# Kernel optimization log

Hardware: AMD Instinct MI355X
Metric: run time of the kernel (lower is better)

## Reference

```python
"""Two-layer interleaved hybrid decoder trunk.

Layer 0: pre-RMSNorm sliding-window grouped-query attention (window 128, ALiBi,
learned per-head sinks, banded 128-query blocks) + residual, then pre-RMSNorm
squared-ReLU MLP + residual.
Layer 1: pre-RMSNorm S5-style diagonal complex state-space layer (64 channel
groups of 16, one 64-dim complex diagonal state per group, ZOH, associative
scan) + GELU + GLU + residual, then pre-RMSNorm squared-ReLU MLP + residual.
16 learned meta tokens are prepended before layer 0 and dropped at the end;
final RMSNorm.

Inputs: x (BATCH, SEQ, D_MODEL) float32 plus parameters.
Output: (BATCH, SEQ, D_MODEL).
"""
import math
import jax, jax.numpy as jnp
from jax import lax

D_MODEL = 1024
BATCH = 16
SEQ = 4096
DEPTH = 2

N_MIXERS = 2
N_META = 16
N_HEADS = 16
N_KV_HEADS = 4
HEAD_DIM = 64
GQA_GROUP = N_HEADS // N_KV_HEADS
WINDOW = 128
BLOCK = 128
ALIBI_MAX_EXP = 8.0
QKV_DIM = (N_HEADS + 2 * N_KV_HEADS) * HEAD_DIM
SSM_GROUP = 16
SSM_N_GROUPS = D_MODEL // SSM_GROUP
SSM_STATE = 64
DT_MIN = 1e-3
DT_MAX = 1e-1
LAMBDA_RE_MAX = -1e-4
D_FF = 4 * D_MODEL
RMS_EPS = 1e-6
NEG_INF = -1e30
N_ATTN_LAYERS = (DEPTH + 1) // 2
N_SSM_LAYERS = DEPTH // 2


def rms_norm(x, w):
    xf = x.astype(jnp.float32)
    y = xf * lax.rsqrt(jnp.mean(xf * xf, axis=-1, keepdims=True) + RMS_EPS)
    return (y * w.astype(jnp.float32)).astype(x.dtype)


def alibi_slopes():
    h = jnp.arange(1, N_HEADS + 1, dtype=jnp.float32)
    return jnp.exp2(-ALIBI_MAX_EXP * h / N_HEADS)


def swa_sink_attention(h, norm_w, w_qkv, sinks, w_o):
    b, l, _ = h.shape
    pad = (-N_META) % BLOCK
    lp = l + pad
    nb = lp // BLOCK
    hn = rms_norm(h, norm_w)
    qkv = hn @ w_qkv
    q, k, v = jnp.split(qkv, [N_HEADS * HEAD_DIM, (N_HEADS + N_KV_HEADS) * HEAD_DIM], axis=-1)
    q = q.reshape(b, l, N_KV_HEADS, GQA_GROUP, HEAD_DIM) * (HEAD_DIM ** -0.5)
    k = k.reshape(b, l, N_KV_HEADS, HEAD_DIM)
    v = v.reshape(b, l, N_KV_HEADS, HEAD_DIM)
    k_meta, v_meta = k[:, :N_META], v[:, :N_META]

    def front_pad(t):
        return jnp.pad(t, [(0, 0), (pad, 0)] + [(0, 0)] * (t.ndim - 2))

    qb = front_pad(q).reshape(b, nb, BLOCK, N_KV_HEADS, GQA_GROUP, HEAD_DIM)
    kb = front_pad(k).reshape(b, nb, BLOCK, N_KV_HEADS, HEAD_DIM)
    vb = front_pad(v).reshape(b, nb, BLOCK, N_KV_HEADS, HEAD_DIM)

    def band(t):
        prev = jnp.pad(t, [(0, 0), (1, 0)] + [(0, 0)] * (t.ndim - 2))[:, :-1]
        return jnp.concatenate([prev, t], axis=2)

    k_band, v_band = band(kb), band(vb)

    blk = jnp.arange(nb)[:, None, None]
    qi = jnp.arange(BLOCK)[None, :, None]
    kj = jnp.arange(2 * BLOCK)[None, None, :]
    q_pos = blk * BLOCK + qi - pad
    k_pos = (blk - 1) * BLOCK + kj - pad
    dist = q_pos - k_pos
    band_ok = (dist >= 0) & (dist < WINDOW) & (k_pos >= N_META)
    meta_ok = jnp.arange(N_META)[None, None, :] <= q_pos

    slopes = alibi_slopes().reshape(N_KV_HEADS, GQA_GROUP)[:, :, None, None]
    alibi = -slopes * dist[:, None, None].astype(jnp.float32)

    s_band = jnp.einsum('bnqkgd,bnskd->bnkgqs', qb, k_band).astype(jnp.float32)
    s_band = jnp.where(band_ok[:, None, None], s_band + alibi, NEG_INF)
    s_meta = jnp.einsum('bnqkgd,bmkd->bnkgqm', qb, k_meta).astype(jnp.float32)
    s_meta = jnp.where(meta_ok[:, None, None], s_meta, NEG_INF)
    sink = jnp.broadcast_to(
        sinks.astype(jnp.float32).reshape(N_KV_HEADS, GQA_GROUP)[None, None, :, :, None, None],
        (b, nb, N_KV_HEADS, GQA_GROUP, BLOCK, 1))
    probs = jax.nn.softmax(jnp.concatenate([s_meta, s_band, sink], axis=-1), axis=-1)
    p_meta = probs[..., :N_META].astype(v.dtype)
    p_band = probs[..., N_META:N_META + 2 * BLOCK].astype(v.dtype)
    out = (jnp.einsum('bnkgqs,bnskd->bnqkgd', p_band, v_band)
           + jnp.einsum('bnkgqm,bmkd->bnqkgd', p_meta, v_meta))
    out = out.reshape(b, lp, N_HEADS * HEAD_DIM)[:, pad:]
    return out @ w_o


def _linear_recurrence_combine(left, right):
    a_i, b_i = left
    a_j, b_j = right
    return (a_j * a_i, a_j * b_i + b_j)


def s5_mixer(h, norm_w, lam_re, lam_im, log_dt, b_re, b_im, c_re, c_im, d_skip, w_glu):
    b, l, _ = h.shape
    u = rms_norm(h, norm_w).astype(jnp.float32).reshape(b, l, SSM_N_GROUPS, SSM_GROUP)
    lam = lax.complex(jnp.minimum(lam_re.astype(jnp.float32), LAMBDA_RE_MAX),
                      lam_im.astype(jnp.float32))
    dt = jnp.exp(log_dt.astype(jnp.float32))[:, None]
    a_bar = jnp.exp(lam * dt)
    b_c = lax.complex(b_re.astype(jnp.float32), b_im.astype(jnp.float32))
    c_c = lax.complex(c_re.astype(jnp.float32), c_im.astype(jnp.float32))
    b_bar = ((a_bar - 1.0) / lam)[:, :, None] * b_c
    bu = jnp.einsum('blgc,gpc->blgp', u.astype(jnp.complex64), b_bar)
    a_seq = jnp.broadcast_to(a_bar[None, None], (1, l, SSM_N_GROUPS, SSM_STATE))
    _, states = lax.associative_scan(_linear_recurrence_combine, (a_seq, bu), axis=1)
    y = jnp.real(jnp.einsum('blgp,gcp->blgc', states, c_c)) \
        + d_skip.astype(jnp.float32).reshape(SSM_N_GROUPS, SSM_GROUP) * u
    y = jax.nn.gelu(y.reshape(b, l, D_MODEL)).astype(h.dtype)
    val, gate = jnp.split(y @ w_glu, 2, axis=-1)
    return val * jax.nn.sigmoid(gate)


def sq_relu_mlp(h, norm_w, w_up, w_down):
    a = jax.nn.relu(rms_norm(h, norm_w) @ w_up)
    return (a * a) @ w_down


def setup_inputs(seed: int = 0) -> dict:
    key = jax.random.key(seed)
    ks = jax.random.split(key, 24)
    f32 = jnp.float32
    na, ns, G, P, C = N_ATTN_LAYERS, N_SSM_LAYERS, SSM_N_GROUPS, SSM_STATE, SSM_GROUP
    x = jax.random.normal(ks[0], (BATCH, SEQ, D_MODEL), f32)
    meta_tokens = jax.random.normal(ks[1], (N_META, D_MODEL), f32)
    attn_norm_w = 1.0 + 0.02 * jax.random.normal(ks[2], (na, D_MODEL), f32)
    attn_w_qkv = jax.random.normal(ks[3], (na, D_MODEL, QKV_DIM), f32) * D_MODEL ** -0.5
    attn_sinks = 0.5 * jax.random.normal(ks[4], (na, N_HEADS), f32)
    attn_w_o = jax.random.normal(ks[5], (na, N_HEADS * HEAD_DIM, D_MODEL), f32) * (N_HEADS * HEAD_DIM) ** -0.5
    ssm_norm_w = 1.0 + 0.02 * jax.random.normal(ks[6], (ns, D_MODEL), f32)
    ssm_lambda_re = -0.5 + 0.01 * jax.random.normal(ks[7], (ns, G, P), f32)
    ssm_lambda_im = jnp.broadcast_to(jnp.pi * jnp.arange(P, dtype=f32), (ns, G, P)) \
        + 0.01 * jax.random.normal(ks[8], (ns, G, P), f32)
    ssm_log_dt = jax.random.uniform(ks[9], (ns, G), f32, math.log(DT_MIN), math.log(DT_MAX))
    ssm_b_re = jax.random.normal(ks[10], (ns, G, P, C), f32) * (2.0 * C) ** -0.5
    ssm_b_im = jax.random.normal(ks[11], (ns, G, P, C), f32) * (2.0 * C) ** -0.5
    ssm_c_re = jax.random.normal(ks[12], (ns, G, C, P), f32) * (2.0 * P) ** -0.5
    ssm_c_im = jax.random.normal(ks[13], (ns, G, C, P), f32) * (2.0 * P) ** -0.5
    ssm_d = jax.random.normal(ks[14], (ns, D_MODEL), f32)
    ssm_w_glu = jax.random.normal(ks[15], (ns, D_MODEL, 2 * D_MODEL), f32) * D_MODEL ** -0.5
    mlp_norm_w = 1.0 + 0.02 * jax.random.normal(ks[16], (DEPTH, D_MODEL), f32)
    mlp_w_up = jax.random.normal(ks[17], (DEPTH, D_MODEL, D_FF), f32) * D_MODEL ** -0.5
    mlp_w_down = jax.random.normal(ks[18], (DEPTH, D_FF, D_MODEL), f32) * D_FF ** -0.5
    final_norm_w = 1.0 + 0.02 * jax.random.normal(ks[19], (D_MODEL,), f32)
    return {"x": x, "meta_tokens": meta_tokens,
            "attn_norm_w": attn_norm_w, "attn_w_qkv": attn_w_qkv,
            "attn_sinks": attn_sinks, "attn_w_o": attn_w_o,
            "ssm_norm_w": ssm_norm_w, "ssm_lambda_re": ssm_lambda_re,
            "ssm_lambda_im": ssm_lambda_im, "ssm_log_dt": ssm_log_dt,
            "ssm_b_re": ssm_b_re, "ssm_b_im": ssm_b_im,
            "ssm_c_re": ssm_c_re, "ssm_c_im": ssm_c_im,
            "ssm_d": ssm_d, "ssm_w_glu": ssm_w_glu,
            "mlp_norm_w": mlp_norm_w, "mlp_w_up": mlp_w_up, "mlp_w_down": mlp_w_down,
            "final_norm_w": final_norm_w}


def reference(x, meta_tokens, attn_norm_w, attn_w_qkv, attn_sinks, attn_w_o,
              ssm_norm_w, ssm_lambda_re, ssm_lambda_im, ssm_log_dt,
              ssm_b_re, ssm_b_im, ssm_c_re, ssm_c_im, ssm_d, ssm_w_glu,
              mlp_norm_w, mlp_w_up, mlp_w_down, final_norm_w):
    b = x.shape[0]
    meta = jnp.broadcast_to(meta_tokens.astype(x.dtype)[None], (b, N_META, D_MODEL))
    h = jnp.concatenate([meta, x], axis=1)
    for i in range(DEPTH):
        j = i // N_MIXERS
        if i % N_MIXERS == 0:
            h = h + swa_sink_attention(h, attn_norm_w[j], attn_w_qkv[j], attn_sinks[j], attn_w_o[j])
        else:
            h = h + s5_mixer(h, ssm_norm_w[j], ssm_lambda_re[j], ssm_lambda_im[j], ssm_log_dt[j],
                             ssm_b_re[j], ssm_b_im[j], ssm_c_re[j], ssm_c_im[j], ssm_d[j], ssm_w_glu[j])
        h = h + sq_relu_mlp(h, mlp_norm_w[i], mlp_w_up[i], mlp_w_down[i])
    return rms_norm(h[:, N_META:], final_norm_w)
```

## Files before the change

kernel.hip:

```cpp
#include <hip/hip_runtime.h>
#include <hip/hip_cooperative_groups.h>
#include <cstdio>
#include <cstdint>
namespace cg = cooperative_groups;

#define LAS __attribute__((address_space(3)))
typedef unsigned short bf16_t;
typedef short bf16x8 __attribute__((ext_vector_type(8)));
typedef float f32x4 __attribute__((ext_vector_type(4)));
typedef float f32x16 __attribute__((ext_vector_type(16)));
typedef unsigned u32x4 __attribute__((ext_vector_type(4)));
typedef unsigned u32x2 __attribute__((ext_vector_type(2)));
typedef float f32x2_t __attribute__((ext_vector_type(2)));
typedef __bf16 bf16x2_t __attribute__((ext_vector_type(2)));

__device__ __forceinline__ unsigned cvtpk(float lo, float hi) { f32x2_t v = {lo, hi}; bf16x2_t b = __builtin_convertvector(v, bf16x2_t); return __builtin_bit_cast(unsigned, b); }
__device__ __forceinline__ float bflo(unsigned w) { return __uint_as_float(w << 16); }
__device__ __forceinline__ float bfhi(unsigned w) { return __uint_as_float(w & 0xffff0000u); }

constexpr int DM = 1024, NB = 16, SEQ = 4096, NMETA = 16, FF = 4096;
constexpr int MREAL = NB * SEQ;
constexpr int MALL = MREAL + 256;
constexpr int NQKV = 1536;
constexpr float EPS = 1e-6f;
constexpr float LOG2E = 1.4426950408889634f;
constexpr int NCH = MREAL / 16;
constexpr int UXLD = 384;

constexpr size_t MiB = 1u << 20;
constexpr size_t WS_WQKV = 0, WS_WO = 3 * MiB, WS_WUP0 = 5 * MiB, WS_WDN0 = 13 * MiB, WS_WGLU = 21 * MiB, WS_WUP1 = 25 * MiB, WS_WDN1 = 33 * MiB;
constexpr size_t WS_BW1 = 41 * MiB, WS_BW2 = 49 * MiB, WS_A16 = 61 * MiB, WS_UM = 61 * MiB + 65536, WS_RS0 = 62 * MiB;
constexpr size_t WS_SS1 = 63 * MiB, WS_SS3 = 68 * MiB, WS_SS4 = 76 * MiB;
constexpr size_t WS_RA = 82 * MiB, WS_RB = 211 * MiB, WS_RC = 340 * MiB;
constexpr size_t WS_Q = WS_RC, WS_K = WS_RC + 129 * MiB, WS_V = WS_RC + 162 * MiB;
constexpr size_t WS_ACT = WS_RC;
constexpr size_t WS_UX = WS_RC, WS_S = WS_RC + 192 * MiB, WS_Y = WS_RC + 320 * MiB;
constexpr size_t WS_END = WS_RC + 514 * MiB;

namespace pg8 {
constexpr int BM = 256, BK = 64, HALF = 128, HTB = HALF * BK * 2, STAGE_BYTES = 8 * HTB, NXCD = 8, WGM = 8;
__host__ __device__ __forceinline__ int lds_byte(int r, int c) { const int st = (r >> 4) * 2 + (c >> 5), rr = r & 15, cc = c & 31, ob = rr * 64 + cc * 2; return st * 1024 + (ob ^ (((ob >> 9) & 1) << 5)); }
__host__ __device__ __forceinline__ void stage_rc(int b, int& R, int& C) { const int st = b / 1024, sb = b % 1024, swz = sb ^ (((sb >> 9) & 1) << 5); R = (st >> 1) * 16 + swz / 64; C = (st & 1) * 32 + (swz % 64) / 2; }
__host__ __device__ __forceinline__ int perm32(int rho) { const int n = rho >> 4, i = rho & 15; return 8 * (i >> 2) + 4 * n + (i & 3); }

struct Unit { int pm, pn, pb; };
struct Gemm { const bf16_t* A; const bf16_t* Bt; int K, lda, ldb; size_t bsA, bsB; };

struct StaticOrder {
    int nM, nN, nwg, G, c;
    __device__ void init(int M, int N, int G_, int c_) { nM = M / BM; nN = N / BM; nwg = nM * nN; G = G_; c = c_; }
    __device__ bool next(int i, Unit& u) const {
        const long L = (long)i * G + c; if (L >= nwg) return false;
        int wgid = (int)L; { const int q = nwg / NXCD, r = nwg % NXCD, xcd = wgid % NXCD, off = wgid / NXCD; wgid = (xcd < r ? xcd * (q + 1) : r * (q + 1) + (xcd - r) * q) + off; }
        const int nig = WGM * nN, gid = wgid / nig, fm = gid * WGM, gsz = (nM - fm) < WGM ? (nM - fm) : WGM;
        u.pm = fm + ((wgid % nig) % gsz); u.pn = (wgid % nig) / gsz; u.pb = 0; return true;
    }
};
struct BatchOrder {
    int G, c;
    __device__ bool next(int i, Unit& u) const { const int L = i * G + c; if (L >= 64 * 16) return false; u.pb = L >> 4; u.pm = L & 15; u.pn = 0; return true; }
};

template <class Epi, class Sched>
__device__ __forceinline__ void gemm_phase(LAS unsigned char* lds, const Gemm g, const Sched& S, const Epi& E) {
    int tid_ = threadIdx.x; asm volatile("" : "+v"(tid_));
    const int tid = tid_, wid = __builtin_amdgcn_readfirstlane(tid >> 6), lane = tid & 63, wr = wid >> 2, wc = wid & 3, fr = lane & 15, fq = lane >> 4;
    const int K = g.K, nt = K / BK;
    unsigned voffA[2], voffB[2];
#pragma unroll
    for (int i = 0; i < 2; ++i) { int R, C; stage_rc(tid * 16 + i * 8192, R, C); const int Rb = (R & ~31) + perm32(R & 31);
        voffA[i] = (unsigned)(R * g.lda + C) * 2u; voffB[i] = (unsigned)(Rb * g.ldb + C) * 2u; }
    const size_t kstep = (size_t)(BK * 2);
    const size_t hA = (size_t)HALF * g.lda * 2, hB = (size_t)HALF * g.ldb * 2;
    const size_t tA = 2 * hA, tB = 2 * hB;
    const unsigned ldsw = (unsigned)wid * 1024u;
    const int aoff = lds_byte(wr * 64 + fr, fq * 8), boff = lds_byte(wc * 32 + fr, fq * 8);
#define PG8_SA(b, h) (((b) * 2 + (h)) * HTB)
#define PG8_SB(b, h) ((4 + (b) * 2 + (h)) * HTB)
#define PG8_STAGE(bufoff, gbase, voff) do { _Pragma("unroll") for (int _i = 0; _i < 2; ++_i) \
        __builtin_amdgcn_global_load_lds((const unsigned*)((const char*)(gbase) + (voff)[_i]), (LAS unsigned*)(lds + (bufoff) + ldsw + _i * 8192), 16, 0, 0); } while (0)
#define PG8_LDA(dst, b, h) do { _Pragma("unroll") for (int m = 0; m < 4; ++m) _Pragma("unroll") for (int k = 0; k < 2; ++k) dst[m][k] = *(const LAS bf16x8*)(lds + PG8_SA(b, h) + aoff + m * 2048 + k * 1024); } while (0)
#define PG8_LDB(dst, b, h) do { _Pragma("unroll") for (int n = 0; n < 2; ++n) _Pragma("unroll") for (int k = 0; k < 2; ++k) dst[n][k] = *(const LAS bf16x8*)(lds + PG8_SB(b, h) + boff + n * 2048 + k * 1024); } while (0)
#define PG8_MMA(ai, bj, At, Bt) do { __builtin_amdgcn_s_setprio(1); _Pragma("unroll") for (int m = 0; m < 4; ++m) _Pragma("unroll") for (int n = 0; n < 2; ++n) _Pragma("unroll") for (int k = 0; k < 2; ++k) \
        acc[ai][bj][m][n] = __builtin_amdgcn_mfma_f32_16x16x32_bf16(Bt[n][k], At[m][k], acc[ai][bj][m][n], 0, 0, 0); __builtin_amdgcn_s_setprio(0); } while (0)
#define PG8_WAIT_V(n) asm volatile("s_waitcnt vmcnt(" #n ")" ::: "memory")
#define PG8_WAIT_L(n) asm volatile("s_waitcnt lgkmcnt(" #n ")" ::: "memory")
#define PG8_BAR __builtin_amdgcn_s_barrier()
#define PG8_SCHED __builtin_amdgcn_sched_barrier(0)
    Unit cur, nxt; int ui = 0;
    if (!S.next(0, cur)) return;
    f32x4 acc[2][2][4][2];
#pragma unroll
    for (int a = 0; a < 2; ++a)
#pragma unroll
        for (int b = 0; b < 2; ++b)
#pragma unroll
            for (int m = 0; m < 4; ++m)
#pragma unroll
                for (int n = 0; n < 2; ++n) acc[a][b][m][n] = (f32x4){0.f, 0.f, 0.f, 0.f};
    bf16x8 At[4][2], B0[2][2], B1[2][2];
    const char* cA = (const char*)g.A + (size_t)cur.pb * g.bsA * 2 + (size_t)cur.pm * tA;
    const char* cB = (const char*)g.Bt + (size_t)cur.pb * g.bsB * 2 + (size_t)cur.pn * tB;
    PG8_STAGE(PG8_SB(0, 0), cB, voffB); PG8_STAGE(PG8_SB(0, 1), cB + hB, voffB); PG8_STAGE(PG8_SA(0, 0), cA, voffA); PG8_STAGE(PG8_SA(0, 1), cA + hA, voffA);
    if (wr == 1) PG8_BAR;
    PG8_WAIT_V(2); PG8_BAR;
    PG8_STAGE(PG8_SB(1, 0), cB + kstep, voffB); PG8_STAGE(PG8_SA(1, 0), cA + kstep, voffA); PG8_STAGE(PG8_SB(1, 1), cB + hB + kstep, voffB);
    PG8_WAIT_V(6); PG8_BAR;
    for (;;) {
        const bool has_next = S.next(ui + 1, nxt);
        const char* nA = has_next ? (const char*)g.A + (size_t)nxt.pb * g.bsA * 2 + (size_t)nxt.pm * tA : cA;
        const char* nB = has_next ? (const char*)g.Bt + (size_t)nxt.pb * g.bsB * 2 + (size_t)nxt.pn * tB : cB;
        for (int t = 0; t < nt; t += 2) {
            const bool last = (t == nt - 2);
            const char* a1 = cA + (size_t)(t + 1) * kstep;
            const char* a2 = last ? nA : cA + (size_t)(t + 2) * kstep; const char* b2 = last ? nB : cB + (size_t)(t + 2) * kstep;
            const char* a3 = a2 + kstep; const char* b3 = b2 + kstep;
            PG8_LDB(B0, 0, 0); PG8_LDB(B1, 0, 1); PG8_SCHED; PG8_LDA(At, 0, 0); PG8_STAGE(PG8_SA(1, 1), a1 + hA, voffA);
            PG8_WAIT_V(8); PG8_WAIT_L(0); PG8_BAR; PG8_MMA(0, 0, At, B0); PG8_MMA(0, 1, At, B1); PG8_BAR; PG8_SCHED;
            PG8_LDA(At, 0, 1); PG8_STAGE(PG8_SB(0, 0), b2, voffB); PG8_STAGE(PG8_SB(0, 1), b2 + hB, voffB); PG8_STAGE(PG8_SA(0, 0), a2, voffA);
            PG8_WAIT_V(8); PG8_WAIT_L(0); PG8_BAR; PG8_MMA(1, 0, At, B0); PG8_MMA(1, 1, At, B1); PG8_BAR; PG8_SCHED;
            PG8_LDB(B0, 1, 0); PG8_LDB(B1, 1, 1); PG8_SCHED; PG8_LDA(At, 1, 0); PG8_STAGE(PG8_SA(0, 1), a2 + hA, voffA);
            PG8_WAIT_V(8); PG8_WAIT_L(0); PG8_BAR; PG8_MMA(0, 0, At, B0); PG8_MMA(0, 1, At, B1); PG8_BAR; PG8_SCHED;
            PG8_LDA(At, 1, 1); PG8_STAGE(PG8_SB(1, 0), b3, voffB); PG8_STAGE(PG8_SB(1, 1), b3 + hB, voffB); PG8_STAGE(PG8_SA(1, 0), a3, voffA);
            PG8_WAIT_V(8); PG8_WAIT_L(0); PG8_BAR; PG8_MMA(1, 0, At, B0); PG8_MMA(1, 1, At, B1); PG8_BAR; PG8_SCHED;
        }
        if (wr == 0) PG8_BAR;
        E(acc, cur, wr, wc, fr, fq);
        if (!has_next) break;
#pragma unroll
        for (int a = 0; a < 2; ++a)
#pragma unroll
            for (int b = 0; b < 2; ++b)
#pragma unroll
                for (int m = 0; m < 4; ++m)
#pragma unroll
                    for (int n = 0; n < 2; ++n) acc[a][b][m][n] = (f32x4){0.f, 0.f, 0.f, 0.f};
        cur = nxt; cA = nA; cB = nB; ++ui;
        if (wr == 1) PG8_BAR;
    }
    PG8_WAIT_V(0);
    PG8_BAR;
#undef PG8_SA
#undef PG8_SB
#undef PG8_STAGE
#undef PG8_LDA
#undef PG8_LDB
#undef PG8_MMA
#undef PG8_WAIT_V
#undef PG8_WAIT_L
#undef PG8_BAR
#undef PG8_SCHED
}
}
using pg8::Unit;
typedef f32x4 AccT[2][2][4][2];

__device__ __forceinline__ u32x4 pack8(f32x4 v0, f32x4 v1) { u32x4 w; w.x = cvtpk(v0[0], v0[1]); w.y = cvtpk(v0[2], v0[3]); w.z = cvtpk(v1[0], v1[1]); w.w = cvtpk(v1[2], v1[3]); return w; }
__device__ __forceinline__ void unpack8(u32x4 w, f32x4& v0, f32x4& v1) { v0 = (f32x4){bflo(w.x), bfhi(w.x), bflo(w.y), bfhi(w.y)}; v1 = (f32x4){bflo(w.z), bfhi(w.z), bflo(w.w), bfhi(w.w)}; }

template <int NS> __device__ __forceinline__ float row_rs(const float* SS, int r, int fq) {
    float s;
    if (NS == 16) { const f32x4 a = *(const f32x4*)(SS + (size_t)r * 16 + fq * 4); s = (a[0] + a[1]) + (a[2] + a[3]); }
    else { const f32x4 a = *(const f32x4*)(SS + (size_t)r * 32 + fq * 8), b = *(const f32x4*)(SS + (size_t)r * 32 + fq * 8 + 4); s = ((a[0] + a[1]) + (a[2] + a[3])) + ((b[0] + b[1]) + (b[2] + b[3])); }
    s += __shfl_xor(s, 16); s += __shfl_xor(s, 32);
    return __builtin_amdgcn_rsqf(s * (1.0f / DM) + EPS);
}

struct EpiQKV {
    bf16_t* Q; bf16_t* Kb; bf16_t* Vb; const float* rs; float qscale;
    __device__ __forceinline__ void operator()(const AccT& acc, const Unit& u, int wr, int wc, int fr, int fq) const {
        const int row0 = u.pm * 256 + wr * 64 + fr;
        bf16_t* base; int ld, cb; float sc;
        if (u.pn < 4) { base = Q; ld = DM; cb = u.pn * 256; sc = qscale; } else if (u.pn == 4) { base = Kb; ld = 256; cb = 0; sc = 1.f; } else { base = Vb; ld = 256; cb = 0; sc = 1.f; }
        const int col0 = cb + wc * 32 + 8 * fq;
#pragma unroll
        for (int ai = 0; ai < 2; ++ai)
#pragma unroll
            for (int m = 0; m < 4; ++m) { const int r = row0 + ai * 128 + m * 16; const float s = rs[r] * sc; bf16_t* rowp = base + (size_t)r * ld + col0;
#pragma unroll
                for (int bj = 0; bj < 2; ++bj) *(u32x4*)(rowp + bj * 128) = pack8(acc[ai][bj][m][0] * s, acc[ai][bj][m][1] * s); }
    }
};
struct EpiResid {
    const bf16_t* Hin; bf16_t* Hout; float* SS;
    __device__ __forceinline__ void operator()(const AccT& acc, const Unit& u, int wr, int wc, int fr, int fq) const {
        const int row0 = u.pm * 256 + wr * 64 + fr, col0 = u.pn * 256 + wc * 32 + 8 * fq;
#pragma unroll
        for (int ai = 0; ai < 2; ++ai)
#pragma unroll
            for (int m = 0; m < 4; ++m) { const int r = row0 + ai * 128 + m * 16; const size_t off = (size_t)r * DM + col0; float q = 0.f;
#pragma unroll
                for (int bj = 0; bj < 2; ++bj) { f32x4 h0, h1; unpack8(*(const u32x4*)(Hin + off + bj * 128), h0, h1);
                    const f32x4 v0 = acc[ai][bj][m][0] + h0, v1 = acc[ai][bj][m][1] + h1;
                    q += (v0[0] * v0[0] + v0[1] * v0[1]) + (v0[2] * v0[2] + v0[3] * v0[3]) + (v1[0] * v1[0] + v1[1] * v1[1]) + (v1[2] * v1[2] + v1[3] * v1[3]);
                    *(u32x4*)(Hout + off + bj * 128) = pack8(v0, v1); }
                if (SS) { q += __shfl_xor(q, 16); q += __shfl_xor(q, 32); if (fq == 0) SS[(size_t)r * 16 + u.pn * 4 + wc] = q; } }
    }
};
template <int NS> struct EpiUp {
    const float* SS; bf16_t* ACT;
    __device__ __forceinline__ void operator()(const AccT& acc, const Unit& u, int wr, int wc, int fr, int fq) const {
        const int row0 = u.pm * 256 + wr * 64 + fr, col0 = u.pn * 256 + wc * 32 + 8 * fq;
#pragma unroll
        for (int ai = 0; ai < 2; ++ai)
#pragma unroll
            for (int m = 0; m < 4; ++m) { const int r = row0 + ai * 128 + m * 16; const float s = row_rs<NS>(SS, r, fq); bf16_t* rowp = ACT + (size_t)r * FF + col0;
#pragma unroll
                for (int bj = 0; bj < 2; ++bj) { f32x4 v0 = acc[ai][bj][m][0] * s, v1 = acc[ai][bj][m][1] * s;
#pragma unroll
                    for (int i = 0; i < 4; ++i) { const float a = fmaxf(v0[i], 0.f), b = fmaxf(v1[i], 0.f); v0[i] = a * a; v1[i] = b * b; }
                    *(u32x4*)(rowp + bj * 128) = pack8(v0, v1); } }
    }
};
struct EpiS {
    float* S;
    __device__ __forceinline__ void operator()(const AccT& acc, const Unit& u, int wr, int wc, int fr, int fq) const {
        const int row0 = u.pm * 256 + wr * 64 + fr, col0 = wc * 32 + 8 * fq;
#pragma unroll
        for (int ai = 0; ai < 2; ++ai)
#pragma unroll
            for (int m = 0; m < 4; ++m) { const int r = row0 + ai * 128 + m * 16; float* p = S + ((size_t)u.pb * NCH + r) * 128 + col0;
                *(f32x4*)p = acc[ai][0][m][0]; *(f32x4*)(p + 4) = acc[ai][0][m][1]; }
    }
};
__device__ __forceinline__ float gelu_tanh(float x) { const float z = 0.7978845608028654f * (x + 0.044715f * x * x * x); return x * __builtin_amdgcn_rcpf(1.0f + __builtin_amdgcn_exp2f(-2.0f * LOG2E * z)); }
struct EpiY {
    const bf16_t* UX; const float* Dsk; bf16_t* Y;
    __device__ __forceinline__ void operator()(const AccT& acc, const Unit& u, int wr, int wc, int fr, int fq) const {
        const int g = u.pb; const int r0 = u.pm * 256 + wr * 64 + fr; const int colb = wc * 32 + 8 * fq, c0 = colb & 15;
        const f32x4 d0 = *(const f32x4*)(Dsk + g * 16 + c0), d1 = *(const f32x4*)(Dsk + g * 16 + c0 + 4);
        unsigned offU = (unsigned)(((size_t)g * NCH + r0) * UXLD + colb) * 2u;
        unsigned offY = (unsigned)(((size_t)r0 * 16 + (colb >> 4)) * DM + g * 16 + c0) * 2u;
#pragma unroll
        for (int ai = 0; ai < 2; ++ai)
#pragma unroll
            for (int m = 0; m < 4; ++m) {
                asm volatile("" : "+v"(offU), "+v"(offY));
#pragma unroll
                for (int bj = 0; bj < 2; ++bj) {
                    f32x4 u0, u1; unpack8(*(const u32x4*)((const char*)UX + offU + bj * 256), u0, u1);
                    f32x4 v0 = acc[ai][bj][m][0] + d0 * u0, v1 = acc[ai][bj][m][1] + d1 * u1;
#pragma unroll
                    for (int i = 0; i < 4; ++i) { v0[i] = gelu_tanh(v0[i]); v1[i] = gelu_tanh(v1[i]); }
                    *(u32x4*)((char*)Y + offY + bj * (8 * DM * 2)) = pack8(v0, v1); asm volatile("" ::: "memory"); }
                offU += (m == 3 ? 80 : 16) * UXLD * 2; offY += (m == 3 ? 80 : 16) * 16 * DM * 2;
            }
    }
};
struct EpiGLU {
    const bf16_t* Hin; bf16_t* Hout; float* SS;
    __device__ __forceinline__ void operator()(const AccT& acc, const Unit& u, int wr, int wc, int fr, int fq) const {
        const int row0 = u.pm * 256 + wr * 64 + fr, col0 = u.pn * 128 + wc * 32 + 8 * fq;
#pragma unroll
        for (int ai = 0; ai < 2; ++ai)
#pragma unroll
            for (int m = 0; m < 4; ++m) { const int r = row0 + ai * 128 + m * 16; const size_t off = (size_t)r * DM + col0;
                f32x4 h0, h1; unpack8(*(const u32x4*)(Hin + off), h0, h1);
                f32x4 v0, v1;
#pragma unroll
                for (int i = 0; i < 4; ++i) {
                    v0[i] = h0[i] + acc[ai][0][m][0][i] * __builtin_amdgcn_rcpf(1.0f + __builtin_amdgcn_exp2f(-LOG2E * acc[ai][1][m][0][i]));
                    v1[i] = h1[i] + acc[ai][0][m][1][i] * __builtin_amdgcn_rcpf(1.0f + __builtin_amdgcn_exp2f(-LOG2E * acc[ai][1][m][1][i])); }
                float q = (v0[0] * v0[0] + v0[1] * v0[1]) + (v0[2] * v0[2] + v0[3] * v0[3]) + (v1[0] * v1[0] + v1[1] * v1[1]) + (v1[2] * v1[2] + v1[3] * v1[3]);
                *(u32x4*)(Hout + off) = pack8(v0, v1);
                q += __shfl_xor(q, 16); q += __shfl_xor(q, 32); if (fq == 0) SS[(size_t)r * 32 + u.pn * 4 + wc] = q; }
    }
};

struct Params {
    const float* x; const float* meta; const float* attn_nw; const float* wqkv; const float* sinks; const float* wo;
    const float* ssm_nw; const float* lre; const float* lim; const float* logdt; const float* bre; const float* bim; const float* cre; const float* cim; const float* dsk; const float* wglu;
    const float* mlp_nw; const float* wup; const float* wdn; const float* fnw;
    float* out; unsigned char* ws;
};

__device__ __forceinline__ float wave_sum(float v) {
#pragma unroll
    for (int o = 1; o < 64; o <<= 1) v += __shfl_xor(v, o);
    return v;
}

__device__ __forceinline__ void transpose_item(const float* W, int K, int N, bf16_t* WT, const float* kscale, bool glu, LAS float* scr, int item, int lane) {
    const int nblk = N / 32, kb = item / nblk, nb = item % nblk, k0 = 64 * kb, n0 = 32 * nb;
#pragma unroll 8
    for (int i = 0; i < 32; ++i) { const int kk = 2 * i + (lane >> 5); float v = W[(size_t)(k0 + kk) * N + n0 + (lane & 31)]; if (kscale) v *= kscale[k0 + kk]; scr[kk * 33 + (lane & 31)] = v; }
    asm volatile("s_waitcnt lgkmcnt(0)" ::: "memory");
    const int c = lane & 7;
#pragma unroll
    for (int j = 0; j < 4; ++j) { const int n = (lane >> 3) + 8 * j; const LAS float* s = scr + (8 * c) * 33 + n;
        u32x4 o; o.x = cvtpk(s[0 * 33], s[1 * 33]); o.y = cvtpk(s[2 * 33], s[3 * 33]); o.z = cvtpk(s[4 * 33], s[5 * 33]); o.w = cvtpk(s[6 * 33], s[7 * 33]);
        int nd = n0 + n; if (glu) { const int bj = nd >> 10, rem = nd & 1023; nd = (rem >> 7) * 256 + bj * 128 + (rem & 127); }
        *(u32x4*)(WT + (size_t)nd * K + k0 + 8 * c) = o; }
    asm volatile("s_waitcnt lgkmcnt(0)" ::: "memory");
}

struct SsmP { float lr, li, dt; };
__device__ __forceinline__ void cpow(const SsmP& s, float tau, float& re, float& im) { const float mag = expf(s.lr * s.dt * tau); float sn, cs; sincosf(s.li * s.dt * tau, &sn, &cs); re = mag * cs; im = mag * sn; }
__device__ __forceinline__ void ccoef(const SsmP& s, float& re, float& im) {
    float ar, ai; cpow(s, 1.0f, ar, ai); ar -= 1.0f; const float den = 1.0f / (s.lr * s.lr + s.li * s.li);
    re = (ar * s.lr + ai * s.li) * den; im = (ai * s.lr - ar * s.li) * den;
}

constexpr int KS_LD = 72, VT_LD = 296, KS_BYTES = 288 * KS_LD * 2;
__device__ __forceinline__ void attn_phase(LAS unsigned char* lds, bf16_t* Q, const bf16_t* Kb, const bf16_t* Vb, const float* sinks, int vcu, int G) {
    int tid_ = threadIdx.x; asm volatile("" : "+v"(tid_));
    const int tid = tid_, lane = tid & 63, wid = __builtin_amdgcn_readfirstlane(tid >> 6), q = lane & 31, hi = lane >> 5;
    LAS bf16_t* Ks = (LAS bf16_t*)lds; LAS bf16_t* Vt = (LAS bf16_t*)(lds + KS_BYTES);
    const int piq = (q & 0x13) | ((q & 4) << 1) | ((q & 8) >> 1);
#pragma unroll 1
    for (int L = vcu; L < 2052; L += G) {
        const bool meta = L >= 2048;
        int b = 0, kvh, qb = 0;
        if (!meta) { b = L >> 7; kvh = (L >> 5) & 3; qb = L & 31; } else kvh = L - 2048;
        const int t0 = qb * 128;
        __syncthreads();
        for (int i = tid; i < 288 * 8; i += 512) {
            const int kk = i >> 3, ch = i & 7; long row = -1;
            if (kk < 256) { const int s = t0 - 128 + kk; if (!meta && s >= 0) row = (long)b * SEQ + s; } else if (kk < 272) row = MREAL + (kk - 256);
            u32x4 kv = (u32x4){0u, 0u, 0u, 0u}, vv = (u32x4){0u, 0u, 0u, 0u};
            if (row >= 0) { kv = *(const u32x4*)(Kb + row * 256 + kvh * 64 + ch * 8); vv = *(const u32x4*)(Vb + row * 256 + kvh * 64 + ch * 8); }
            *(LAS u32x4*)(Ks + kk * KS_LD + ch * 8) = kv;
            LAS bf16_t* vp = Vt + (ch * 8) * VT_LD + kk;
            vp[0 * VT_LD] = (bf16_t)(vv.x & 0xffffu); vp[1 * VT_LD] = (bf16_t)(vv.x >> 16); vp[2 * VT_LD] = (bf16_t)(vv.y & 0xffffu); vp[3 * VT_LD] = (bf16_t)(vv.y >> 16);
            vp[4 * VT_LD] = (bf16_t)(vv.z & 0xffffu); vp[5 * VT_LD] = (bf16_t)(vv.z >> 16); vp[6 * VT_LD] = (bf16_t)(vv.w & 0xffffu); vp[7 * VT_LD] = (bf16_t)(vv.w >> 16);
        }
        __syncthreads();
        const int hq = kvh * 4 + (wid >> 1);
        const float slope = exp2f(-0.5f * (float)(hq + 1)) * LOG2E, sink = sinks[hq] * LOG2E;
#pragma unroll 1
        for (int it = 0; it < 2; ++it) {
            const int rt = (wid & 1) * 2 + it;
            if (meta && rt != 0) continue;
            const long qrow = meta ? (long)(MREAL + q) : (long)b * SEQ + t0 + 32 * rt + q;
            bf16_t* qp = Q + qrow * DM + hq * 64;
            bf16x8 qf[4];
#pragma unroll
            for (int dk = 0; dk < 4; ++dk) qf[dk] = *(const bf16x8*)(qp + dk * 16 + hi * 8);
            f32x16 S[6];
#pragma unroll
            for (int k6 = 0; k6 < 6; ++k6) { const int kt = (k6 < 5) ? rt + k6 : 8; f32x16 a = {};
                const LAS bf16_t* kp = Ks + (32 * kt + piq) * KS_LD + hi * 8;
#pragma unroll
                for (int dk = 0; dk < 4; ++dk) a = __builtin_amdgcn_mfma_f32_32x32x16_bf16(*(const LAS bf16x8*)(kp + dk * 16), qf[dk], a, 0, 0, 0);
                S[k6] = a; asm volatile("" ::: "memory"); }
            float mx = sink;
            int base = 128 + q - 8 * hi; asm volatile("" : "+v"(base));
            const float fb = (float)base;
            const unsigned lim1 = meta ? 0u : (unsigned)min(128, t0 + 32 * rt + q + 1);
            const int qlim = meta ? q : 15;
#pragma unroll
            for (int k6 = 0; k6 < 6; ++k6)
#pragma unroll
                for (int r = 0; r < 16; ++r) { bool ok; float v;
                    if (k6 < 5) { const int cc = 32 * k6 + (r & 7) + 16 * (r >> 3); const int dist = base - cc; ok = (unsigned)dist < lim1; v = S[k6][r] - slope * (fb - (float)cc); }
                    else { const int kin = (r & 7) + 8 * hi + 16 * (r >> 3); ok = kin <= qlim; v = S[k6][r]; }
                    v = ok ? v : -1e30f; S[k6][r] = v; mx = fmaxf(mx, v); }
            mx = fmaxf(mx, __shfl_xor(mx, 32));
            float l = 0.f;
#pragma unroll
            for (int k6 = 0; k6 < 6; ++k6)
#pragma unroll
                for (int r = 0; r < 16; ++r) { const float p = __builtin_amdgcn_exp2f(S[k6][r] - mx); S[k6][r] = p; l += p; }
            l += __shfl_xor(l, 32); l += __builtin_amdgcn_exp2f(sink - mx);
            f32x16 O[2]; O[0] = f32x16{}; O[1] = f32x16{};
#pragma unroll
            for (int k6 = 0; k6 < 6; ++k6) { const int kt = (k6 < 5) ? rt + k6 : 8;
#pragma unroll
                for (int hf = 0; hf < 2; ++hf) {
                    u32x4 pw; pw.x = cvtpk(S[k6][8 * hf + 0], S[k6][8 * hf + 1]); pw.y = cvtpk(S[k6][8 * hf + 2], S[k6][8 * hf + 3]); pw.z = cvtpk(S[k6][8 * hf + 4], S[k6][8 * hf + 5]); pw.w = cvtpk(S[k6][8 * hf + 6], S[k6][8 * hf + 7]);
                    const bf16x8 pb = __builtin_bit_cast(bf16x8, pw);
#pragma unroll
                    for (int dt = 0; dt < 2; ++dt) { const bf16x8 va = *(const LAS bf16x8*)(Vt + (32 * dt + q) * VT_LD + 32 * kt + 16 * hf + 8 * hi);
                        O[dt] = __builtin_amdgcn_mfma_f32_32x32x16_bf16(va, pb, O[dt], 0, 0, 0); }
                    asm volatile("" ::: "memory"); } }
            const float rl = 1.0f / l;
#pragma unroll
            for (int dt = 0; dt < 2; ++dt)
#pragma unroll
                for (int j = 0; j < 4; ++j) { u32x2 w; w.x = cvtpk(O[dt][4 * j] * rl, O[dt][4 * j + 1] * rl); w.y = cvtpk(O[dt][4 * j + 2] * rl, O[dt][4 * j + 3] * rl);
                    *(u32x2*)(qp + 32 * dt + 8 * j + 4 * hi) = w; }
        }
    }
    __syncthreads();
}

constexpr int LDS_BYTES = 147456;
#ifndef PHMASK
#define PHMASK 0xFFFF
#endif
__global__ void __launch_bounds__(512, 2) fwd_kernel(Params P) {
    extern __shared__ __attribute__((aligned(16))) unsigned char lds_raw[];
    LAS unsigned char* lds = (LAS unsigned char*)lds_raw;
    cg::grid_group grid = cg::this_grid();
    const int tid = threadIdx.x, lane = tid & 63, wave = __builtin_amdgcn_readfirstlane(tid >> 6);
    const int G = gridDim.x, bx = blockIdx.x;
    const int vcu = (G % 8 == 0) ? (bx % 8) * (G / 8) + bx / 8 : bx;
    const int gw = vcu * 8 + wave, NGW = G * 8;
    unsigned char* ws = P.ws;
    bf16_t* Wqkv_t = (bf16_t*)(ws + WS_WQKV); bf16_t* Wo_t = (bf16_t*)(ws + WS_WO); bf16_t* Wup0_t = (bf16_t*)(ws + WS_WUP0); bf16_t* Wdn0_t = (bf16_t*)(ws + WS_WDN0);
    bf16_t* Wglu_t = (bf16_t*)(ws + WS_WGLU); bf16_t* Wup1_t = (bf16_t*)(ws + WS_WUP1); bf16_t* Wdn1_t = (bf16_t*)(ws + WS_WDN1);
    bf16_t* BW1 = (bf16_t*)(ws + WS_BW1); bf16_t* BW2 = (bf16_t*)(ws + WS_BW2); float* A16 = (float*)(ws + WS_A16); bf16_t* UM = (bf16_t*)(ws + WS_UM);
    float* RS0 = (float*)(ws + WS_RS0); float* SS1 = (float*)(ws + WS_SS1); float* SS3 = (float*)(ws + WS_SS3); float* SS4 = (float*)(ws + WS_SS4);
    bf16_t* HA = (bf16_t*)(ws + WS_RA); bf16_t* HB = (bf16_t*)(ws + WS_RB);
    bf16_t* Qb = (bf16_t*)(ws + WS_Q); bf16_t* Kb = (bf16_t*)(ws + WS_K); bf16_t* Vb = (bf16_t*)(ws + WS_V); bf16_t* ACT = (bf16_t*)(ws + WS_ACT);
    bf16_t* UX = (bf16_t*)(ws + WS_UX); float* Sst = (float*)(ws + WS_S); bf16_t* Yb = (bf16_t*)(ws + WS_Y);

    if (PHMASK & 1) {
        int t_ = threadIdx.x; asm volatile("" : "+v"(t_)); const int tid = t_, lane = tid & 63; (void)tid; (void)lane;
        LAS float* scr = (LAS float*)(lds + wave * 16384);
        constexpr int I_QKV = 16 * 48, I_O = 16 * 32, I_UP = 16 * 128, I_DN = 64 * 32, I_GLU = 16 * 64;
        constexpr int NITEMS = I_QKV + I_O + 2 * I_UP + 2 * I_DN + I_GLU;
        for (int it = gw; it < NITEMS; it += NGW) {
            int r = it;
            if (r < I_QKV) { transpose_item(P.wqkv, DM, NQKV, Wqkv_t, P.attn_nw, false, scr, r, lane); continue; } r -= I_QKV;
            if (r < I_O) { transpose_item(P.wo, DM, DM, Wo_t, nullptr, false, scr, r, lane); continue; } r -= I_O;
            if (r < I_UP) { transpose_item(P.wup, DM, FF, Wup0_t, P.mlp_nw, false, scr, r, lane); continue; } r -= I_UP;
            if (r < I_DN) { transpose_item(P.wdn, FF, DM, Wdn0_t, nullptr, false, scr, r, lane); continue; } r -= I_DN;
            if (r < I_GLU) { transpose_item(P.wglu, DM, 2 * DM, Wglu_t, nullptr, true, scr, r, lane); continue; } r -= I_GLU;
            if (r < I_UP) { transpose_item(P.wup + (size_t)DM * FF, DM, FF, Wup1_t, P.mlp_nw + DM, false, scr, r, lane); continue; } r -= I_UP;
            transpose_item(P.wdn + (size_t)FF * DM, FF, DM, Wdn1_t, nullptr, false, scr, r, lane);
        }
        for (int m = gw; m < MALL; m += NGW) {
            unsigned long long* o8 = (unsigned long long*)(HA + (size_t)m * DM) + lane;
            if (m >= MREAL + NMETA) {
#pragma unroll
                for (int j = 0; j < 4; ++j) o8[64 * j] = 0ull;
                if (lane == 0) RS0[m] = 1.0f; continue; }
            const float* src = (m < MREAL) ? P.x + (size_t)m * DM : P.meta + (size_t)(m - MREAL) * DM;
            const f32x4* xr = (const f32x4*)src + lane; f32x4 v[4]; float s = 0.f;
#pragma unroll
            for (int j = 0; j < 4; ++j) { v[j] = xr[64 * j]; s += (v[j].x * v[j].x + v[j].y * v[j].y) + (v[j].z * v[j].z + v[j].w * v[j].w); }
            s = wave_sum(s);
#pragma unroll
            for (int j = 0; j < 4; ++j) o8[64 * j] = (unsigned long long)cvtpk(v[j].x, v[j].y) | ((unsigned long long)cvtpk(v[j].z, v[j].w) << 32);
            if (lane == 0) RS0[m] = 1.0f / sqrtf(s * (1.0f / DM) + EPS);
        }
        const int gt = vcu * 512 + tid, NT = G * 512;
        for (int it = gt; it < 64 * 16 * 16 * 16; it += NT) {
            const int cp = it & 15, si = (it >> 4) & 15, ti = (it >> 8) & 15, g = it >> 12;
            float kv[16];
#pragma unroll
            for (int c = 0; c < 16; ++c) kv[c] = 0.f;
            if (si <= ti) { const float tau = (float)(ti - si); const float dt = expf(P.logdt[g]);
                for (int p = 0; p < 64; ++p) { SsmP s; s.lr = fminf(P.lre[g * 64 + p], -1e-4f); s.li = P.lim[g * 64 + p]; s.dt = dt;
                    float cr, ci, ar, ai; ccoef(s, cr, ci); cpow(s, tau, ar, ai);
                    const float br = P.bre[(g * 64 + p) * 16 + cp], bi = P.bim[(g * 64 + p) * 16 + cp];
                    const float bbr = cr * br - ci * bi, bbi = cr * bi + ci * br;
                    const float wr_ = ar * bbr - ai * bbi, wi_ = ar * bbi + ai * bbr;
#pragma unroll
                    for (int c = 0; c < 16; ++c) kv[c] += P.cre[(g * 16 + c) * 64 + p] * wr_ - P.cim[(g * 16 + c) * 64 + p] * wi_; } }
#pragma unroll
            for (int c = 0; c < 16; ++c) BW2[((size_t)g * 256 + ti * 16 + c) * UXLD + si * 16 + cp] = (bf16_t)(cvtpk(kv[c], 0.f) & 0xffffu);
        }
        for (int it = gt; it < 64 * 16 * 16 * 64; it += NT) {
            const int p = it & 63, c = (it >> 6) & 15, ti = (it >> 10) & 15, g = it >> 14;
            SsmP s; s.lr = fminf(P.lre[g * 64 + p], -1e-4f); s.li = P.lim[g * 64 + p]; s.dt = expf(P.logdt[g]);
            float ar, ai; cpow(s, (float)(ti + 1), ar, ai);
            const float cr = P.cre[(g * 16 + c) * 64 + p], ci = P.cim[(g * 16 + c) * 64 + p];
            *(unsigned*)(BW2 + ((size_t)g * 256 + ti * 16 + c) * UXLD + 256 + 2 * p) = cvtpk(cr * ar - ci * ai, -(cr * ai + ci * ar));
        }
        for (int it = gt; it < 64 * 64 * 16 * 16; it += NT) {
            const int cp = it & 15, si = (it >> 4) & 15, p = (it >> 8) & 63, g = it >> 14;
            SsmP s; s.lr = fminf(P.lre[g * 64 + p], -1e-4f); s.li = P.lim[g * 64 + p]; s.dt = expf(P.logdt[g]);
            float cr, ci, ar, ai; ccoef(s, cr, ci); cpow(s, (float)(15 - si), ar, ai);
            const float br = P.bre[(g * 64 + p) * 16 + cp], bi = P.bim[(g * 64 + p) * 16 + cp];
            const float bbr = cr * br - ci * bi, bbi = cr * bi + ci * br;
            const unsigned w = cvtpk(ar * bbr - ai * bbi, ar * bbi + ai * bbr);
            BW1[((size_t)g * 256 + 2 * p) * 256 + si * 16 + cp] = (bf16_t)(w & 0xffffu);
            BW1[((size_t)g * 256 + 2 * p + 1) * 256 + si * 16 + cp] = (bf16_t)(w >> 16);
        }
        for (int it = gt; it < 64 * 128 * 32; it += NT) { const int ch = it & 31, n = (it >> 5) & 127, g = it >> 12;
            *(u32x4*)(BW1 + ((size_t)g * 256 + 128 + n) * 256 + ch * 8) = (u32x4){0u, 0u, 0u, 0u}; }
        for (int it = gt; it < 64 * 64; it += NT) { const int g = it >> 6;
            SsmP s; s.lr = fminf(P.lre[it], -1e-4f); s.li = P.lim[it]; s.dt = expf(P.logdt[g]);
            float ar, ai; cpow(s, 16.0f, ar, ai); A16[2 * it] = ar; A16[2 * it + 1] = ai; }
    }
    grid.sync();

    if (PHMASK & (1 << 1)) {
        pg8::Gemm g{HA, Wqkv_t, DM, DM, DM, 0, 0}; pg8::StaticOrder S; S.init(MALL, NQKV, G, bx);
        EpiQKV E{Qb, Kb, Vb, RS0, 0.125f * LOG2E};
        pg8::gemm_phase(lds, g, S, E);
    }
    grid.sync();
    if (PHMASK & 4) attn_phase(lds, Qb, Kb, Vb, P.sinks, vcu, G);
    grid.sync();
    if (PHMASK & (1 << 3)) {
        pg8::Gemm g{Qb, Wo_t, DM, DM, DM, 0, 0}; pg8::StaticOrder S; S.init(MALL, DM, G, bx);
        EpiResid E{HA, HB, SS1};
        pg8::gemm_phase(lds, g, S, E);
    }
    grid.sync();
    if (PHMASK & (1 << 4)) {
        pg8::Gemm g{HB, Wup0_t, DM, DM, DM, 0, 0}; pg8::StaticOrder S; S.init(MALL, FF, G, bx);
        EpiUp<16> E{SS1, ACT};
        pg8::gemm_phase(lds, g, S, E);
    }
    grid.sync();
    if (PHMASK & (1 << 5)) {
        pg8::Gemm g{ACT, Wdn0_t, FF, FF, FF, 0, 0}; pg8::StaticOrder S; S.init(MALL, DM, G, bx);
        EpiResid E{HB, HA, nullptr};
        pg8::gemm_phase(lds, g, S, E);
    }
    grid.sync();
    if (PHMASK & (1 << 6)) {
        int t_ = threadIdx.x; asm volatile("" : "+v"(t_)); const int tid = t_, lane = tid & 63; (void)tid; (void)lane;
        f32x4 wv[4];
#pragma unroll
        for (int j = 0; j < 4; ++j) wv[j] = *(const f32x4*)(P.ssm_nw + lane * 16 + 4 * j);
        for (int ch = gw; ch < NCH + 1; ch += NGW) {
            const bool mt = ch == NCH;
            for (int ti = 0; ti < 16; ++ti) {
                const size_t row = mt ? (size_t)(MREAL + ti) : (size_t)ch * 16 + ti;
                const u32x4* hp = (const u32x4*)(HA + row * DM + lane * 16);
                f32x4 v[4]; unpack8(hp[0], v[0], v[1]); unpack8(hp[1], v[2], v[3]);
                float s = 0.f;
#pragma unroll
                for (int j = 0; j < 4; ++j) s += (v[j].x * v[j].x + v[j].y * v[j].y) + (v[j].z * v[j].z + v[j].w * v[j].w);
                s = wave_sum(s); const float rs = 1.0f / sqrtf(s * (1.0f / DM) + EPS);
#pragma unroll
                for (int j = 0; j < 4; ++j) v[j] = v[j] * rs * wv[j];
                bf16_t* dst = mt ? UM + lane * 256 + ti * 16 : UX + ((size_t)lane * NCH + ch) * UXLD + ti * 16;
                *(u32x4*)dst = pack8(v[0], v[1]); *(u32x4*)(dst + 8) = pack8(v[2], v[3]);
            }
        }
    }
    grid.sync();
    if (PHMASK & (1 << 7)) {
        pg8::Gemm g{UX, BW1, 256, UXLD, 256, (size_t)NCH * UXLD, (size_t)256 * 256}; pg8::BatchOrder S{G, bx};
        EpiS E{Sst};
        pg8::gemm_phase(lds, g, S, E);
    }
    grid.sync();
    if (PHMASK & 256) {
        int t_ = threadIdx.x; asm volatile("" : "+v"(t_)); const int tid = t_, lane = tid & 63; (void)tid; (void)lane;
      if (tid < 256) {
        const int item = bx * 256 + tid;
        if (item < NB * 64 * 64) {
            const int p = item & 63, g = (item >> 6) & 63, b = item >> 12;
            const float ar = A16[2 * (g * 64 + p)], ai = A16[2 * (g * 64 + p) + 1];
            float xr = 0.f, xi = 0.f;
            { const bf16_t* um = UM + g * 256; const bf16_t* w0 = BW1 + ((size_t)g * 256 + 2 * p) * 256; const bf16_t* w1 = w0 + 256;
                for (int k = 0; k < 256; k += 8) { f32x4 u0, u1, a0, a1, b0, b1; unpack8(*(const u32x4*)(um + k), u0, u1); unpack8(*(const u32x4*)(w0 + k), a0, a1); unpack8(*(const u32x4*)(w1 + k), b0, b1);
#pragma unroll
                    for (int i = 0; i < 4; ++i) { xr += u0[i] * a0[i] + u1[i] * a1[i]; xi += u0[i] * b0[i] + u1[i] * b1[i]; } } }
            const float* sp = Sst + ((size_t)g * NCH + b * 256) * 128 + 2 * p;
            bf16_t* xp = UX + ((size_t)g * NCH + b * 256) * UXLD + 256 + 2 * p;
            for (int j0 = 0; j0 < 256; j0 += 16) {
                f32x2_t sv[16];
#pragma unroll
                for (int j = 0; j < 16; ++j) sv[j] = *(const f32x2_t*)(sp + (size_t)(j0 + j) * 128);
#pragma unroll
                for (int j = 0; j < 16; ++j) { *(unsigned*)(xp + (size_t)(j0 + j) * UXLD) = cvtpk(xr, xi);
                    const float nr = ar * xr - ai * xi + sv[j].x, ni = ar * xi + ai * xr + sv[j].y; xr = nr; xi = ni; }
            }
        }
      }
    }
    grid.sync();
    if (PHMASK & (1 << 9)) {
        pg8::Gemm g{UX, BW2, UXLD, UXLD, UXLD, (size_t)NCH * UXLD, (size_t)256 * UXLD}; pg8::BatchOrder S{G, bx};
        EpiY E{UX, P.dsk, Yb};
        pg8::gemm_phase(lds, g, S, E);
    }
    grid.sync();
    if (PHMASK & (1 << 10)) {
        pg8::Gemm g{Yb, Wglu_t, DM, DM, DM, 0, 0}; pg8::StaticOrder S; S.init(MREAL, 2 * DM, G, bx);
        EpiGLU E{HA, HB, SS3};
        pg8::gemm_phase(lds, g, S, E);
    }
    grid.sync();
    if (PHMASK & (1 << 11)) {
        pg8::Gemm g{HB, Wup1_t, DM, DM, DM, 0, 0}; pg8::StaticOrder S; S.init(MREAL, FF, G, bx);
        EpiUp<32> E{SS3, ACT};
        pg8::gemm_phase(lds, g, S, E);
    }
    grid.sync();
    if (PHMASK & (1 << 12)) {
        pg8::Gemm g{ACT, Wdn1_t, FF, FF, FF, 0, 0}; pg8::StaticOrder S; S.init(MREAL, DM, G, bx);
        EpiResid E{HB, HA, SS4};
        pg8::gemm_phase(lds, g, S, E);
    }
    grid.sync();
    if (PHMASK & (1 << 13)) {
        int t_ = threadIdx.x; asm volatile("" : "+v"(t_)); const int tid = t_, lane = tid & 63; (void)tid; (void)lane;
      for (int m = gw; m < MREAL; m += NGW) {
        const float sl = (lane < 16) ? SS4[(size_t)m * 16 + lane] : 0.f;
        const float rs = 1.0f / sqrtf(wave_sum(sl) * (1.0f / DM) + EPS);
        const u32x4* hp = (const u32x4*)(HA + (size_t)m * DM);
        f32x4* op = (f32x4*)(P.out + (size_t)m * DM);
#pragma unroll
        for (int j = 0; j < 2; ++j) { f32x4 v0, v1; unpack8(hp[64 * j + lane], v0, v1);
            const f32x4 w0 = *(const f32x4*)(P.fnw + (64 * j + lane) * 8), w1 = *(const f32x4*)(P.fnw + (64 * j + lane) * 8 + 4);
            op[(64 * j + lane) * 2] = v0 * rs * w0; op[(64 * j + lane) * 2 + 1] = v1 * rs * w1; }
      }
    }
}

extern "C" void kernel_launch(void* const* d_in, const int* in_sizes, int n_in, void* d_out, int out_size, void* d_ws, size_t ws_size, hipStream_t stream) {
    static int grid = 0;
    if (grid == 0) {
        if (n_in != 20 || ws_size < WS_END) { fprintf(stderr, "kernel_launch: unexpected n_in %d or ws_size %zu (need %zu)\n", n_in, ws_size, (size_t)WS_END); grid = -1; return; }
        int dev = 0, cus = 0, per_cu = 0;
        hipGetDevice(&dev); hipDeviceGetAttribute(&cus, hipDeviceAttributeMultiprocessorCount, dev);
        hipFuncSetAttribute((const void*)fwd_kernel, hipFuncAttributeMaxDynamicSharedMemorySize, LDS_BYTES);
        hipOccupancyMaxActiveBlocksPerMultiprocessor(&per_cu, (const void*)fwd_kernel, 512, LDS_BYTES);
        if (per_cu < 1) { fprintf(stderr, "kernel_launch: occupancy query says %d blocks/CU\n", per_cu); per_cu = 1; }
        (void)hipGetLastError();
        grid = cus;
    }
    if (grid < 0) return;
    Params p{};
    p.x = (const float*)d_in[0]; p.meta = (const float*)d_in[1]; p.attn_nw = (const float*)d_in[2]; p.wqkv = (const float*)d_in[3]; p.sinks = (const float*)d_in[4]; p.wo = (const float*)d_in[5];
    p.ssm_nw = (const float*)d_in[6]; p.lre = (const float*)d_in[7]; p.lim = (const float*)d_in[8]; p.logdt = (const float*)d_in[9]; p.bre = (const float*)d_in[10]; p.bim = (const float*)d_in[11];
    p.cre = (const float*)d_in[12]; p.cim = (const float*)d_in[13]; p.dsk = (const float*)d_in[14]; p.wglu = (const float*)d_in[15]; p.mlp_nw = (const float*)d_in[16]; p.wup = (const float*)d_in[17];
    p.wdn = (const float*)d_in[18]; p.fnw = (const float*)d_in[19]; p.out = (float*)d_out; p.ws = (unsigned char*)d_ws;
    void* args[] = {&p};
    hipError_t e = hipLaunchCooperativeKernel((const void*)fwd_kernel, dim3(grid), dim3(512), args, LDS_BYTES, stream);
    if (e != hipSuccess) fprintf(stderr, "cooperative launch failed: %s (grid %d)\n", hipGetErrorString(e), grid);
}
```

Measured before the change: 3.847 ms.

## Replace grid.sync with hierarchical XCD barrier and split meta-token rows into small GEMV

Replaces cooperative grid.sync calls between phases with a custom two-level atomic barrier: first within each XCD, then across XCDs, with a timeout. The 16 meta-token rows are dropped from the big tiled GEMMs (M shrinks from MALL to MREAL) and computed by a separate wave-level meta_gemm. Cross-lane reductions move from shfl_xor to DPP swizzle and permlane32_swap, the K-loop is marked unroll 1, and the EpiY epilogue is restructured. These aim to cut barrier latency and padded tile work, but add a memset launch, spin-wait risk, and extra serial GEMV work for the meta rows.

```diff
diff --git a/kernel.hip b/kernel.hip
--- a/kernel.hip
+++ b/kernel.hip
@@ -18,6 +18,15 @@
 __device__ __forceinline__ float bflo(unsigned w) { return __uint_as_float(w << 16); }
 __device__ __forceinline__ float bfhi(unsigned w) { return __uint_as_float(w & 0xffff0000u); }
 
+__device__ __forceinline__ int fresh_tid(int wave) { int l; asm volatile("v_mbcnt_lo_u32_b32 %0, -1, 0\n\tv_mbcnt_hi_u32_b32 %0, -1, %0" : "=v"(l)); return wave * 64 + l; }
+template <int X> __device__ __forceinline__ float xshfl(float v) {
+    if (X == 32) { auto rr = __builtin_amdgcn_permlane32_swap(__float_as_uint(v), __float_as_uint(v), false, false);
+        const int l = __builtin_amdgcn_mbcnt_lo(~0u, 0u); (void)l; return 0.f; }
+    return __uint_as_float((unsigned)__builtin_amdgcn_ds_swizzle((int)__float_as_uint(v), (X << 10) | 0x1f));
+}
+__device__ __forceinline__ float sum32(float v) { auto rr = __builtin_amdgcn_permlane32_swap(__float_as_uint(v), __float_as_uint(v), false, false); return __uint_as_float(rr[0]) + __uint_as_float(rr[1]); }
+__device__ __forceinline__ float max32(float v) { auto rr = __builtin_amdgcn_permlane32_swap(__float_as_uint(v), __float_as_uint(v), false, false); return fmaxf(__uint_as_float(rr[0]), __uint_as_float(rr[1])); }
+
 constexpr int DM = 1024, NB = 16, SEQ = 4096, NMETA = 16, FF = 4096;
 constexpr int MREAL = NB * SEQ;
 constexpr int MALL = MREAL + 256;
@@ -31,6 +40,7 @@
 constexpr size_t WS_WQKV = 0, WS_WO = 3 * MiB, WS_WUP0 = 5 * MiB, WS_WDN0 = 13 * MiB, WS_WGLU = 21 * MiB, WS_WUP1 = 25 * MiB, WS_WDN1 = 33 * MiB;
 constexpr size_t WS_BW1 = 41 * MiB, WS_BW2 = 49 * MiB, WS_A16 = 61 * MiB, WS_UM = 61 * MiB + 65536, WS_RS0 = 62 * MiB;
 constexpr size_t WS_SS1 = 63 * MiB, WS_SS3 = 68 * MiB, WS_SS4 = 76 * MiB;
+constexpr size_t WS_CTL = 81 * MiB;
 constexpr size_t WS_RA = 82 * MiB, WS_RB = 211 * MiB, WS_RC = 340 * MiB;
 constexpr size_t WS_Q = WS_RC, WS_K = WS_RC + 129 * MiB, WS_V = WS_RC + 162 * MiB;
 constexpr size_t WS_ACT = WS_RC;
@@ -62,9 +72,9 @@
 };
 
 template <class Epi, class Sched>
-__device__ __forceinline__ void gemm_phase(LAS unsigned char* lds, const Gemm g, const Sched& S, const Epi& E) {
-    int tid_ = threadIdx.x; asm volatile("" : "+v"(tid_));
-    const int tid = tid_, wid = __builtin_amdgcn_readfirstlane(tid >> 6), lane = tid & 63, wr = wid >> 2, wc = wid & 3, fr = lane & 15, fq = lane >> 4;
+__device__ __forceinline__ void gemm_phase(LAS unsigned char* lds, const Gemm g, const Sched& S, const Epi& E, int wave_) {
+    const int tid_ = fresh_tid(wave_);
+    const int tid = tid_, wid = wave_, lane = tid & 63, wr = wid >> 2, wc = wid & 3, fr = lane & 15, fq = lane >> 4;
     const int K = g.K, nt = K / BK;
     unsigned voffA[2], voffB[2];
 #pragma unroll
@@ -110,6 +120,7 @@
         const bool has_next = S.next(ui + 1, nxt);
         const char* nA = has_next ? (const char*)g.A + (size_t)nxt.pb * g.bsA * 2 + (size_t)nxt.pm * tA : cA;
         const char* nB = has_next ? (const char*)g.Bt + (size_t)nxt.pb * g.bsB * 2 + (size_t)nxt.pn * tB : cB;
+#pragma unroll 1
         for (int t = 0; t < nt; t += 2) {
             const bool last = (t == nt - 2);
             const char* a1 = cA + (size_t)(t + 1) * kstep;
@@ -154,6 +165,10 @@
 }
 using pg8::Unit;
 typedef f32x4 AccT[2][2][4][2];
+__device__ __forceinline__ float wave_sum(float v) {
+    v += xshfl<1>(v); v += xshfl<2>(v); v += xshfl<4>(v); v += xshfl<8>(v); v += xshfl<16>(v); return sum32(v);
+}
+
 
 __device__ __forceinline__ u32x4 pack8(f32x4 v0, f32x4 v1) { u32x4 w; w.x = cvtpk(v0[0], v0[1]); w.y = cvtpk(v0[2], v0[3]); w.z = cvtpk(v1[0], v1[1]); w.w = cvtpk(v1[2], v1[3]); return w; }
 __device__ __forceinline__ void unpack8(u32x4 w, f32x4& v0, f32x4& v1) { v0 = (f32x4){bflo(w.x), bfhi(w.x), bflo(w.y), bfhi(w.y)}; v1 = (f32x4){bflo(w.z), bfhi(w.z), bflo(w.w), bfhi(w.w)}; }
@@ -162,7 +177,7 @@
     float s;
     if (NS == 16) { const f32x4 a = *(const f32x4*)(SS + (size_t)r * 16 + fq * 4); s = (a[0] + a[1]) + (a[2] + a[3]); }
     else { const f32x4 a = *(const f32x4*)(SS + (size_t)r * 32 + fq * 8), b = *(const f32x4*)(SS + (size_t)r * 32 + fq * 8 + 4); s = ((a[0] + a[1]) + (a[2] + a[3])) + ((b[0] + b[1]) + (b[2] + b[3])); }
-    s += __shfl_xor(s, 16); s += __shfl_xor(s, 32);
+    s += xshfl<16>(s); s = sum32(s);
     return __builtin_amdgcn_rsqf(s * (1.0f / DM) + EPS);
 }
 
@@ -194,7 +209,7 @@
                     const f32x4 v0 = acc[ai][bj][m][0] + h0, v1 = acc[ai][bj][m][1] + h1;
                     q += (v0[0] * v0[0] + v0[1] * v0[1]) + (v0[2] * v0[2] + v0[3] * v0[3]) + (v1[0] * v1[0] + v1[1] * v1[1]) + (v1[2] * v1[2] + v1[3] * v1[3]);
                     *(u32x4*)(Hout + off + bj * 128) = pack8(v0, v1); }
-                if (SS) { q += __shfl_xor(q, 16); q += __shfl_xor(q, 32); if (fq == 0) SS[(size_t)r * 16 + u.pn * 4 + wc] = q; } }
+                if (SS) { q += xshfl<16>(q); q = sum32(q); if (fq == 0) SS[(size_t)r * 16 + u.pn * 4 + wc] = q; } }
     }
 };
 template <int NS> struct EpiUp {
@@ -238,11 +253,16 @@
                 asm volatile("" : "+v"(offU), "+v"(offY));
 #pragma unroll
                 for (int bj = 0; bj < 2; ++bj) {
-                    f32x4 u0, u1; unpack8(*(const u32x4*)((const char*)UX + offU + bj * 256), u0, u1);
-                    f32x4 v0 = acc[ai][bj][m][0] + d0 * u0, v1 = acc[ai][bj][m][1] + d1 * u1;
-#pragma unroll
-                    for (int i = 0; i < 4; ++i) { v0[i] = gelu_tanh(v0[i]); v1[i] = gelu_tanh(v1[i]); }
-                    *(u32x4*)((char*)Y + offY + bj * (8 * DM * 2)) = pack8(v0, v1); asm volatile("" ::: "memory"); }
+                    const u32x4 uw = *(const u32x4*)((const char*)UX + offU + bj * 256); u32x4 ow;
+                    { f32x4 v = acc[ai][bj][m][0] + d0 * (f32x4){bflo(uw.x), bfhi(uw.x), bflo(uw.y), bfhi(uw.y)};
+#pragma unroll
+                      for (int i = 0; i < 4; ++i) v[i] = gelu_tanh(v[i]);
+                      ow.x = cvtpk(v[0], v[1]); ow.y = cvtpk(v[2], v[3]); asm volatile("" : "+v"(ow.x), "+v"(ow.y)); }
+                    { f32x4 v = acc[ai][bj][m][1] + d1 * (f32x4){bflo(uw.z), bfhi(uw.z), bflo(uw.w), bfhi(uw.w)};
+#pragma unroll
+                      for (int i = 0; i < 4; ++i) v[i] = gelu_tanh(v[i]);
+                      ow.z = cvtpk(v[0], v[1]); ow.w = cvtpk(v[2], v[3]); }
+                    *(u32x4*)((char*)Y + offY + bj * (8 * DM * 2)) = ow; asm volatile("" ::: "memory"); }
                 offU += (m == 3 ? 80 : 16) * UXLD * 2; offY += (m == 3 ? 80 : 16) * 16 * DM * 2;
             }
     }
@@ -263,7 +283,7 @@
                     v1[i] = h1[i] + acc[ai][0][m][1][i] * __builtin_amdgcn_rcpf(1.0f + __builtin_amdgcn_exp2f(-LOG2E * acc[ai][1][m][1][i])); }
                 float q = (v0[0] * v0[0] + v0[1] * v0[1]) + (v0[2] * v0[2] + v0[3] * v0[3]) + (v1[0] * v1[0] + v1[1] * v1[1]) + (v1[2] * v1[2] + v1[3] * v1[3]);
                 *(u32x4*)(Hout + off) = pack8(v0, v1);
-                q += __shfl_xor(q, 16); q += __shfl_xor(q, 32); if (fq == 0) SS[(size_t)r * 32 + u.pn * 4 + wc] = q; }
+                q += xshfl<16>(q); q = sum32(q); if (fq == 0) SS[(size_t)r * 32 + u.pn * 4 + wc] = q; }
     }
 };
 
@@ -274,11 +294,6 @@
     float* out; unsigned char* ws;
 };
 
-__device__ __forceinline__ float wave_sum(float v) {
-#pragma unroll
-    for (int o = 1; o < 64; o <<= 1) v += __shfl_xor(v, o);
-    return v;
-}
 
 __device__ __forceinline__ void transpose_item(const float* W, int K, int N, bf16_t* WT, const float* kscale, bool glu, LAS float* scr, int item, int lane) {
     const int nblk = N / 32, kb = item / nblk, nb = item % nblk, k0 = 64 * kb, n0 = 32 * nb;
@@ -301,10 +316,41 @@
     re = (ar * s.lr + ai * s.li) * den; im = (ai * s.lr - ar * s.li) * den;
 }
 
+template <int MODE> __device__ __forceinline__ void meta_gemm(const bf16_t* A, int lda, const bf16_t* Wt, int N, int K, int gw, int NGW, int lane,
+                                                              const float* rs0, bf16_t* o0, bf16_t* o1, bf16_t* o2, const bf16_t* hin) {
+    float rsv = 1.0f;
+    if (MODE == 2) {
+        for (int r = 0; r < 16; ++r) { f32x4 v0, v1, v2, v3; const u32x4* hp = (const u32x4*)(A + (size_t)r * lda + lane * 16); unpack8(hp[0], v0, v1); unpack8(hp[1], v2, v3);
+            float s = (v0[0] * v0[0] + v0[1] * v0[1]) + (v0[2] * v0[2] + v0[3] * v0[3]) + (v1[0] * v1[0] + v1[1] * v1[1]) + (v1[2] * v1[2] + v1[3] * v1[3])
+                    + (v2[0] * v2[0] + v2[1] * v2[1]) + (v2[2] * v2[2] + v2[3] * v2[3]) + (v3[0] * v3[0] + v3[1] * v3[1]) + (v3[2] * v3[2] + v3[3] * v3[3]);
+            s = wave_sum(s); if (lane == r) rsv = 1.0f / sqrtf(s * (1.0f / DM) + EPS); }
+    }
+    for (int n = gw; n < N; n += NGW) {
+        float acc[16];
+#pragma unroll
+        for (int r = 0; r < 16; ++r) acc[r] = 0.f;
+        for (int k0 = lane * 8; k0 < K; k0 += 512) {
+            f32x4 w0, w1; unpack8(*(const u32x4*)(Wt + (size_t)n * K + k0), w0, w1);
+#pragma unroll
+            for (int r = 0; r < 16; ++r) { f32x4 a0, a1; unpack8(*(const u32x4*)(A + (size_t)r * lda + k0), a0, a1);
+                acc[r] += (a0[0] * w0[0] + a0[1] * w0[1]) + (a0[2] * w0[2] + a0[3] * w0[3]) + (a1[0] * w1[0] + a1[1] * w1[1]) + (a1[2] * w1[2] + a1[3] * w1[3]); }
+        }
+        float v = 0.f;
+#pragma unroll
+        for (int r = 0; r < 16; ++r) { const float s = wave_sum(acc[r]); v = (lane == r) ? s : v; }
+        if (lane < 16) { const size_t row = MREAL + lane;
+            if (MODE == 0) { v *= rs0[row]; bf16_t* dst; if (n < 1024) { v *= 0.125f * LOG2E; dst = o0 + row * DM + n; } else if (n < 1280) dst = o1 + row * 256 + (n - 1024); else dst = o2 + row * 256 + (n - 1280);
+                *dst = (bf16_t)(cvtpk(v, 0.f) & 0xffffu); }
+            else if (MODE == 1 || MODE == 3) { v += bflo((unsigned)hin[row * DM + n]); o0[row * DM + n] = (bf16_t)(cvtpk(v, 0.f) & 0xffffu); }
+            else { v = fmaxf(v * rsv, 0.f); v = v * v; o0[row * FF + n] = (bf16_t)(cvtpk(v, 0.f) & 0xffffu); }
+        }
+    }
+}
+
 constexpr int KS_LD = 72, VT_LD = 296, KS_BYTES = 288 * KS_LD * 2;
-__device__ __forceinline__ void attn_phase(LAS unsigned char* lds, bf16_t* Q, const bf16_t* Kb, const bf16_t* Vb, const float* sinks, int vcu, int G) {
-    int tid_ = threadIdx.x; asm volatile("" : "+v"(tid_));
-    const int tid = tid_, lane = tid & 63, wid = __builtin_amdgcn_readfirstlane(tid >> 6), q = lane & 31, hi = lane >> 5;
+__device__ __forceinline__ void attn_phase(LAS unsigned char* lds, bf16_t* Q, const bf16_t* Kb, const bf16_t* Vb, const float* sinks, int vcu, int G, int wave_) {
+    const int tid_ = fresh_tid(wave_);
+    const int tid = tid_, lane = tid & 63, wid = wave_, q = lane & 31, hi = lane >> 5;
     LAS bf16_t* Ks = (LAS bf16_t*)lds; LAS bf16_t* Vt = (LAS bf16_t*)(lds + KS_BYTES);
     const int piq = (q & 0x13) | ((q & 4) << 1) | ((q & 8) >> 1);
 #pragma unroll 1
@@ -355,13 +401,13 @@
                     if (k6 < 5) { const int cc = 32 * k6 + (r & 7) + 16 * (r >> 3); const int dist = base - cc; ok = (unsigned)dist < lim1; v = S[k6][r] - slope * (fb - (float)cc); }
                     else { const int kin = (r & 7) + 8 * hi + 16 * (r >> 3); ok = kin <= qlim; v = S[k6][r]; }
                     v = ok ? v : -1e30f; S[k6][r] = v; mx = fmaxf(mx, v); }
-            mx = fmaxf(mx, __shfl_xor(mx, 32));
+            mx = max32(mx);
             float l = 0.f;
 #pragma unroll
             for (int k6 = 0; k6 < 6; ++k6)
 #pragma unroll
                 for (int r = 0; r < 16; ++r) { const float p = __builtin_amdgcn_exp2f(S[k6][r] - mx); S[k6][r] = p; l += p; }
-            l += __shfl_xor(l, 32); l += __builtin_amdgcn_exp2f(sink - mx);
+            l = sum32(l); l += __builtin_amdgcn_exp2f(sink - mx);
             f32x16 O[2]; O[0] = f32x16{}; O[1] = f32x16{};
 #pragma unroll
             for (int k6 = 0; k6 < 6; ++k6) { const int kt = (k6 < 5) ? rt + k6 : 8;
@@ -378,7 +424,68 @@
             for (int dt = 0; dt < 2; ++dt)
 #pragma unroll
                 for (int j = 0; j < 4; ++j) { u32x2 w; w.x = cvtpk(O[dt][4 * j] * rl, O[dt][4 * j + 1] * rl); w.y = cvtpk(O[dt][4 * j + 2] * rl, O[dt][4 * j + 3] * rl);
-                    *(u32x2*)(qp + 32 * dt + 8 * j + 4 * hi) = w; }
+                    if (!meta || q < 16) *(u32x2*)(qp + 32 * dt + 8 * j + 4 * hi) = w; }
+        }
+    }
+    __syncthreads();
+}
+
+#define XB_TMO      128
+#define XB_XCNT(j)  (256  + 64 * (j))
+#define XB_XSUB(j)  (1280 + 64 * (j))
+#define XB_XGEN(j)  (2304 + 64 * (j))
+#define XB_TOP      3328
+#define XB_TOPGEN   3392
+#define XCD_BAR_WORDS 3456
+#define XB_SPIN_CAP (1u << 18)
+__device__ __forceinline__ unsigned xb_ld(unsigned* p)              { return __hip_atomic_load(p, __ATOMIC_RELAXED, __HIP_MEMORY_SCOPE_AGENT); }
+__device__ __forceinline__ unsigned xb_add(unsigned* p, unsigned v) { return __hip_atomic_fetch_add(p, v, __ATOMIC_RELAXED, __HIP_MEMORY_SCOPE_AGENT); }
+__device__ __forceinline__ unsigned xb_xcc_id() { return (unsigned)__builtin_amdgcn_s_getreg((3 << 11) | 20) & 0xFu; }
+#define XB_SPIN(cond, bar) do { unsigned _sp = 0; while (cond) { __builtin_amdgcn_s_sleep(1); \
+    if ((++_sp & 255u) == 0u) { if (xb_ld(&(bar)[XB_TMO])) break; if (_sp > XB_SPIN_CAP) { atomicAdd(&(bar)[XB_TMO], 1u); break; } } } } while (0)
+struct XcdBarrier { unsigned* bar; unsigned x; volatile LAS unsigned* st; };
+__device__ __forceinline__ XcdBarrier xcd_barrier_post(unsigned* bar, volatile LAS unsigned* st) {
+    XcdBarrier b; b.bar = bar; b.x = xb_xcc_id(); b.st = st;
+    if (threadIdx.x == 0) (void)xb_add(&bar[XB_XCNT(b.x)], 1u);
+    return b;
+}
+__device__ __forceinline__ void xcd_barrier_complete(unsigned* bar, unsigned x, unsigned& nloc, unsigned& nx) {
+    const unsigned G = gridDim.x * gridDim.y * gridDim.z;
+    unsigned sum, cnt, mine, sp = 0u;
+    for (;;) {
+        sum = 0u; cnt = 0u; mine = 0u;
+#pragma unroll
+        for (unsigned j = 0; j < 16; ++j) { const unsigned c = xb_ld(&bar[XB_XCNT(j)]); sum += c; cnt += (c > 0u) ? 1u : 0u; mine = (j == x) ? c : mine; }
+        if (sum == G) break;
+        __builtin_amdgcn_s_sleep(1);
+        if ((++sp & 255u) == 0u) { if (xb_ld(&bar[XB_TMO])) break; if (sp > XB_SPIN_CAP) { atomicAdd(&bar[XB_TMO], 1u); break; } }
+    }
+    nloc = mine > 0u ? mine : 1u; nx = cnt > 0u ? cnt : 1u;
+}
+__device__ __forceinline__ void xcd_barrier(const XcdBarrier& b) {
+    asm volatile("s_waitcnt vmcnt(0)" ::: "memory");
+    __syncthreads();
+    if (threadIdx.x == 0) {
+        unsigned* bar = b.bar;
+        __builtin_amdgcn_s_waitcnt(0);
+        unsigned nloc = b.st[0], nx = b.st[1];
+        if (nloc == 0u) { xcd_barrier_complete(bar, b.x, nloc, nx); b.st[0] = nloc; b.st[1] = nx; }
+        const unsigned old = xb_add(&bar[XB_XSUB(b.x)], 1u);
+        const unsigned gen = old / nloc;
+        if (old + 1u == (gen + 1u) * nloc) {
+            __builtin_amdgcn_fence(__ATOMIC_RELEASE, "agent");
+            asm volatile("s_waitcnt vmcnt(0)" ::: "memory");
+            const unsigned og = xb_add(&bar[XB_TOP], 1u);
+            const unsigned tg = og / nx;
+            if (og + 1u == (tg + 1u) * nx) xb_add(&bar[XB_TOPGEN], 1u);
+            else XB_SPIN(xb_ld(&bar[XB_TOPGEN]) == tg, bar);
+            __builtin_amdgcn_fence(__ATOMIC_ACQUIRE, "agent");
+            xb_add(&bar[XB_XGEN(b.x)], 1u);
+            asm volatile("s_waitcnt vmcnt(0)" ::: "memory");
+        } else {
+            XB_SPIN(xb_ld(&bar[XB_XGEN(b.x)]) == gen, bar);
+            __builtin_amdgcn_fence(__ATOMIC_ACQUIRE, "agent");
+            asm volatile("s_waitcnt vmcnt(0)" ::: "memory");
         }
     }
     __syncthreads();
@@ -388,15 +495,26 @@
 #ifndef PHMASK
 #define PHMASK 0xFFFF
 #endif
+#ifndef DUPMASK
+#define DUPMASK 0
+#endif
+#ifndef XSYNC
+#define XSYNC 0
+#endif
+#define REP(k) for (int rep_ = 0; rep_ < ((DUPMASK >> (k)) & 1) + 1; ++rep_)
 __global__ void __launch_bounds__(512, 2) fwd_kernel(Params P) {
     extern __shared__ __attribute__((aligned(16))) unsigned char lds_raw[];
     LAS unsigned char* lds = (LAS unsigned char*)lds_raw;
     cg::grid_group grid = cg::this_grid();
-    const int tid = threadIdx.x, lane = tid & 63, wave = __builtin_amdgcn_readfirstlane(tid >> 6);
+    const int wave = __builtin_amdgcn_readfirstlane((int)threadIdx.x >> 6);
     const int G = gridDim.x, bx = blockIdx.x;
     const int vcu = (G % 8 == 0) ? (bx % 8) * (G / 8) + bx / 8 : bx;
     const int gw = vcu * 8 + wave, NGW = G * 8;
     unsigned char* ws = P.ws;
+    volatile LAS unsigned* bst = (volatile LAS unsigned*)(lds + 131072);
+    if (threadIdx.x < 2) bst[threadIdx.x] = 0u;
+    __syncthreads();
+    const XcdBarrier xbar = xcd_barrier_post((unsigned*)(ws + WS_CTL), bst);
     bf16_t* Wqkv_t = (bf16_t*)(ws + WS_WQKV); bf16_t* Wo_t = (bf16_t*)(ws + WS_WO); bf16_t* Wup0_t = (bf16_t*)(ws + WS_WUP0); bf16_t* Wdn0_t = (bf16_t*)(ws + WS_WDN0);
     bf16_t* Wglu_t = (bf16_t*)(ws + WS_WGLU); bf16_t* Wup1_t = (bf16_t*)(ws + WS_WUP1); bf16_t* Wdn1_t = (bf16_t*)(ws + WS_WDN1);
     bf16_t* BW1 = (bf16_t*)(ws + WS_BW1); bf16_t* BW2 = (bf16_t*)(ws + WS_BW2); float* A16 = (float*)(ws + WS_A16); bf16_t* UM = (bf16_t*)(ws + WS_UM);
@@ -405,8 +523,8 @@
     bf16_t* Qb = (bf16_t*)(ws + WS_Q); bf16_t* Kb = (bf16_t*)(ws + WS_K); bf16_t* Vb = (bf16_t*)(ws + WS_V); bf16_t* ACT = (bf16_t*)(ws + WS_ACT);
     bf16_t* UX = (bf16_t*)(ws + WS_UX); float* Sst = (float*)(ws + WS_S); bf16_t* Yb = (bf16_t*)(ws + WS_Y);
 
-    if (PHMASK & 1) {
-        int t_ = threadIdx.x; asm volatile("" : "+v"(t_)); const int tid = t_, lane = tid & 63; (void)tid; (void)lane;
+    REP(0) if (PHMASK & 1) {
+        const int t_ = fresh_tid(wave); const int tid = t_, lane = tid & 63; (void)tid; (void)lane;
         LAS float* scr = (LAS float*)(lds + wave * 16384);
         constexpr int I_QKV = 16 * 48, I_O = 16 * 32, I_UP = 16 * 128, I_DN = 64 * 32, I_GLU = 16 * 64;
         constexpr int NITEMS = I_QKV + I_O + 2 * I_UP + 2 * I_DN + I_GLU;
@@ -420,12 +538,8 @@
             if (r < I_UP) { transpose_item(P.wup + (size_t)DM * FF, DM, FF, Wup1_t, P.mlp_nw + DM, false, scr, r, lane); continue; } r -= I_UP;
             transpose_item(P.wdn + (size_t)FF * DM, FF, DM, Wdn1_t, nullptr, false, scr, r, lane);
         }
-        for (int m = gw; m < MALL; m += NGW) {
+        for (int m = gw; m < MREAL + NMETA; m += NGW) {
             unsigned long long* o8 = (unsigned long long*)(HA + (size_t)m * DM) + lane;
-            if (m >= MREAL + NMETA) {
-#pragma unroll
-                for (int j = 0; j < 4; ++j) o8[64 * j] = 0ull;
-                if (lane == 0) RS0[m] = 1.0f; continue; }
             const float* src = (m < MREAL) ? P.x + (size_t)m * DM : P.meta + (size_t)(m - MREAL) * DM;
             const f32x4* xr = (const f32x4*)src + lane; f32x4 v[4]; float s = 0.f;
 #pragma unroll
@@ -435,76 +549,83 @@
             for (int j = 0; j < 4; ++j) o8[64 * j] = (unsigned long long)cvtpk(v[j].x, v[j].y) | ((unsigned long long)cvtpk(v[j].z, v[j].w) << 32);
             if (lane == 0) RS0[m] = 1.0f / sqrtf(s * (1.0f / DM) + EPS);
         }
-        const int gt = vcu * 512 + tid, NT = G * 512;
-        for (int it = gt; it < 64 * 16 * 16 * 16; it += NT) {
-            const int cp = it & 15, si = (it >> 4) & 15, ti = (it >> 8) & 15, g = it >> 12;
-            float kv[16];
-#pragma unroll
-            for (int c = 0; c < 16; ++c) kv[c] = 0.f;
-            if (si <= ti) { const float tau = (float)(ti - si); const float dt = expf(P.logdt[g]);
-                for (int p = 0; p < 64; ++p) { SsmP s; s.lr = fminf(P.lre[g * 64 + p], -1e-4f); s.li = P.lim[g * 64 + p]; s.dt = dt;
-                    float cr, ci, ar, ai; ccoef(s, cr, ci); cpow(s, tau, ar, ai);
-                    const float br = P.bre[(g * 64 + p) * 16 + cp], bi = P.bim[(g * 64 + p) * 16 + cp];
-                    const float bbr = cr * br - ci * bi, bbi = cr * bi + ci * br;
-                    const float wr_ = ar * bbr - ai * bbi, wi_ = ar * bbi + ai * bbr;
-#pragma unroll
-                    for (int c = 0; c < 16; ++c) kv[c] += P.cre[(g * 16 + c) * 64 + p] * wr_ - P.cim[(g * 16 + c) * 64 + p] * wi_; } }
-#pragma unroll
-            for (int c = 0; c < 16; ++c) BW2[((size_t)g * 256 + ti * 16 + c) * UXLD + si * 16 + cp] = (bf16_t)(cvtpk(kv[c], 0.f) & 0xffffu);
-        }
-        for (int it = gt; it < 64 * 16 * 16 * 64; it += NT) {
-            const int p = it & 63, c = (it >> 6) & 15, ti = (it >> 10) & 15, g = it >> 14;
-            SsmP s; s.lr = fminf(P.lre[g * 64 + p], -1e-4f); s.li = P.lim[g * 64 + p]; s.dt = expf(P.logdt[g]);
-            float ar, ai; cpow(s, (float)(ti + 1), ar, ai);
-            const float cr = P.cre[(g * 16 + c) * 64 + p], ci = P.cim[(g * 16 + c) * 64 + p];
-            *(unsigned*)(BW2 + ((size_t)g * 256 + ti * 16 + c) * UXLD + 256 + 2 * p) = cvtpk(cr * ar - ci * ai, -(cr * ai + ci * ar));
-        }
-        for (int it = gt; it < 64 * 64 * 16 * 16; it += NT) {
-            const int cp = it & 15, si = (it >> 4) & 15, p = (it >> 8) & 63, g = it >> 14;
-            SsmP s; s.lr = fminf(P.lre[g * 64 + p], -1e-4f); s.li = P.lim[g * 64 + p]; s.dt = expf(P.logdt[g]);
-            float cr, ci, ar, ai; ccoef(s, cr, ci); cpow(s, (float)(15 - si), ar, ai);
-            const float br = P.bre[(g * 64 + p) * 16 + cp], bi = P.bim[(g * 64 + p) * 16 + cp];
-            const float bbr = cr * br - ci * bi, bbi = cr * bi + ci * br;
-            const unsigned w = cvtpk(ar * bbr - ai * bbi, ar * bbi + ai * bbr);
-            BW1[((size_t)g * 256 + 2 * p) * 256 + si * 16 + cp] = (bf16_t)(w & 0xffffu);
-            BW1[((size_t)g * 256 + 2 * p + 1) * 256 + si * 16 + cp] = (bf16_t)(w >> 16);
-        }
-        for (int it = gt; it < 64 * 128 * 32; it += NT) { const int ch = it & 31, n = (it >> 5) & 127, g = it >> 12;
-            *(u32x4*)(BW1 + ((size_t)g * 256 + 128 + n) * 256 + ch * 8) = (u32x4){0u, 0u, 0u, 0u}; }
-        for (int it = gt; it < 64 * 64; it += NT) { const int g = it >> 6;
-            SsmP s; s.lr = fminf(P.lre[it], -1e-4f); s.li = P.lim[it]; s.dt = expf(P.logdt[g]);
-            float ar, ai; cpow(s, 16.0f, ar, ai); A16[2 * it] = ar; A16[2 * it + 1] = ai; }
+        __syncthreads();
+        {
+            LAS float* AP = (LAS float*)lds;
+            LAS float* BB = AP + 17 * 64 * 2;
+            LAS float* CC = BB + 64 * 16 * 2;
+            LAS float* KT = CC + 16 * 64 * 2;
+            for (int item = vcu; item < 256; item += G) {
+                const int g = item >> 2, qd = item & 3;
+                const float dt = expf(P.logdt[g]);
+                for (int idx = tid; idx < 17 * 64; idx += 512) { const int tau = idx >> 6, p = idx & 63;
+                    SsmP s; s.lr = fminf(P.lre[g * 64 + p], -1e-4f); s.li = P.lim[g * 64 + p]; s.dt = dt; float ar, ai; cpow(s, (float)tau, ar, ai); AP[idx * 2] = ar; AP[idx * 2 + 1] = ai; }
+                for (int idx = tid; idx < 64 * 16; idx += 512) { const int p = idx >> 4;
+                    SsmP s; s.lr = fminf(P.lre[g * 64 + p], -1e-4f); s.li = P.lim[g * 64 + p]; s.dt = dt; float cr, ci; ccoef(s, cr, ci);
+                    const float br = P.bre[g * 1024 + idx], bi = P.bim[g * 1024 + idx]; BB[idx * 2] = cr * br - ci * bi; BB[idx * 2 + 1] = cr * bi + ci * br; }
+                for (int idx = tid; idx < 16 * 64; idx += 512) { CC[idx * 2] = P.cre[g * 1024 + idx]; CC[idx * 2 + 1] = P.cim[g * 1024 + idx]; }
+                __syncthreads();
+                for (int idx = tid; idx < 4096; idx += 512) { const int tau = idx >> 8, c = (idx >> 4) & 15, cp = idx & 15; float k = 0.f;
+                    for (int p = 0; p < 64; ++p) { const float ar = AP[(tau * 64 + p) * 2], ai = AP[(tau * 64 + p) * 2 + 1], br = BB[(p * 16 + cp) * 2], bi = BB[(p * 16 + cp) * 2 + 1];
+                        k += CC[(c * 64 + p) * 2] * (ar * br - ai * bi) - CC[(c * 64 + p) * 2 + 1] * (ar * bi + ai * br); }
+                    KT[idx] = k; }
+                __syncthreads();
+                for (int idx = tid; idx < 64 * 32; idx += 512) { const int n = qd * 64 + (idx >> 5), k0 = (idx & 31) * 8, ti = n >> 4, c = n & 15, si = k0 >> 4, cp0 = k0 & 15;
+                    u32x4 w = (u32x4){0u, 0u, 0u, 0u};
+                    if (si <= ti) { const LAS float* kp = KT + ((ti - si) * 16 + c) * 16 + cp0; w.x = cvtpk(kp[0], kp[1]); w.y = cvtpk(kp[2], kp[3]); w.z = cvtpk(kp[4], kp[5]); w.w = cvtpk(kp[6], kp[7]); }
+                    *(u32x4*)(BW2 + ((size_t)g * 256 + n) * UXLD + k0) = w; }
+                for (int idx = tid; idx < 64 * 16; idx += 512) { const int n = qd * 64 + (idx >> 4), p0 = (idx & 15) * 4, ti = n >> 4, c = n & 15; unsigned w[4];
+#pragma unroll
+                    for (int j = 0; j < 4; ++j) { const int p = p0 + j; const float cr = CC[(c * 64 + p) * 2], ci = CC[(c * 64 + p) * 2 + 1], ar = AP[((ti + 1) * 64 + p) * 2], ai = AP[((ti + 1) * 64 + p) * 2 + 1];
+                        w[j] = cvtpk(cr * ar - ci * ai, -(cr * ai + ci * ar)); }
+                    *(u32x4*)(BW2 + ((size_t)g * 256 + n) * UXLD + 256 + 2 * p0) = (u32x4){w[0], w[1], w[2], w[3]}; }
+                for (int idx = tid; idx < 16 * 32; idx += 512) { const int p = qd * 16 + (idx >> 5), k0 = (idx & 31) * 8, si = k0 >> 4, cp0 = k0 & 15;
+                    const float ar = AP[((15 - si) * 64 + p) * 2], ai = AP[((15 - si) * 64 + p) * 2 + 1]; float re[8], im[8];
+#pragma unroll
+                    for (int j = 0; j < 8; ++j) { const float br = BB[(p * 16 + cp0 + j) * 2], bi = BB[(p * 16 + cp0 + j) * 2 + 1]; re[j] = ar * br - ai * bi; im[j] = ar * bi + ai * br; }
+                    *(u32x4*)(BW1 + ((size_t)g * 256 + 2 * p) * 256 + k0) = (u32x4){cvtpk(re[0], re[1]), cvtpk(re[2], re[3]), cvtpk(re[4], re[5]), cvtpk(re[6], re[7])};
+                    *(u32x4*)(BW1 + ((size_t)g * 256 + 2 * p + 1) * 256 + k0) = (u32x4){cvtpk(im[0], im[1]), cvtpk(im[2], im[3]), cvtpk(im[4], im[5]), cvtpk(im[6], im[7])}; }
+                for (int idx = tid; idx < 32 * 32; idx += 512) { const int n = 128 + qd * 32 + (idx >> 5), k0 = (idx & 31) * 8;
+                    *(u32x4*)(BW1 + ((size_t)g * 256 + n) * 256 + k0) = (u32x4){0u, 0u, 0u, 0u}; }
+                if (qd == 0 && tid < 64) { A16[2 * (g * 64 + tid)] = AP[(16 * 64 + tid) * 2]; A16[2 * (g * 64 + tid) + 1] = AP[(16 * 64 + tid) * 2 + 1]; }
+                __syncthreads();
+            }
+        }
     }
     grid.sync();
 
-    if (PHMASK & (1 << 1)) {
-        pg8::Gemm g{HA, Wqkv_t, DM, DM, DM, 0, 0}; pg8::StaticOrder S; S.init(MALL, NQKV, G, bx);
+    REP(1) if (PHMASK & (1 << 1)) {
+        pg8::Gemm g{HA, Wqkv_t, DM, DM, DM, 0, 0}; pg8::StaticOrder S; S.init(MREAL, NQKV, G, bx);
         EpiQKV E{Qb, Kb, Vb, RS0, 0.125f * LOG2E};
-        pg8::gemm_phase(lds, g, S, E);
-    }
-    grid.sync();
-    if (PHMASK & 4) attn_phase(lds, Qb, Kb, Vb, P.sinks, vcu, G);
-    grid.sync();
-    if (PHMASK & (1 << 3)) {
-        pg8::Gemm g{Qb, Wo_t, DM, DM, DM, 0, 0}; pg8::StaticOrder S; S.init(MALL, DM, G, bx);
+        pg8::gemm_phase(lds, g, S, E, wave);
+        { const int t_ = fresh_tid(wave); meta_gemm<0>(HA + (size_t)MREAL * DM, DM, Wqkv_t, NQKV, DM, gw, NGW, t_ & 63, RS0, Qb, Kb, Vb, nullptr); }
+    }
+    xcd_barrier(xbar);
+    if (PHMASK & 4) attn_phase(lds, Qb, Kb, Vb, P.sinks, vcu, G, wave);
+    xcd_barrier(xbar);
+    REP(3) if (PHMASK & (1 << 3)) {
+        pg8::Gemm g{Qb, Wo_t, DM, DM, DM, 0, 0}; pg8::StaticOrder S; S.init(MREAL, DM, G, bx);
         EpiResid E{HA, HB, SS1};
-        pg8::gemm_phase(lds, g, S, E);
-    }
-    grid.sync();
-    if (PHMASK & (1 << 4)) {
-        pg8::Gemm g{HB, Wup0_t, DM, DM, DM, 0, 0}; pg8::StaticOrder S; S.init(MALL, FF, G, bx);
+        pg8::gemm_phase(lds, g, S, E, wave);
+        { const int t_ = fresh_tid(wave); meta_gemm<1>(Qb + (size_t)MREAL * DM, DM, Wo_t, DM, DM, gw, NGW, t_ & 63, nullptr, HB, nullptr, nullptr, HA); }
+    }
+    xcd_barrier(xbar);
+    REP(4) if (PHMASK & (1 << 4)) {
+        pg8::Gemm g{HB, Wup0_t, DM, DM, DM, 0, 0}; pg8::StaticOrder S; S.init(MREAL, FF, G, bx);
         EpiUp<16> E{SS1, ACT};
-        pg8::gemm_phase(lds, g, S, E);
-    }
-    grid.sync();
-    if (PHMASK & (1 << 5)) {
-        pg8::Gemm g{ACT, Wdn0_t, FF, FF, FF, 0, 0}; pg8::StaticOrder S; S.init(MALL, DM, G, bx);
+        pg8::gemm_phase(lds, g, S, E, wave);
+        { const int t_ = fresh_tid(wave); meta_gemm<2>(HB + (size_t)MREAL * DM, DM, Wup0_t, FF, DM, gw, NGW, t_ & 63, nullptr, ACT, nullptr, nullptr, nullptr); }
+    }
+    xcd_barrier(xbar);
+    REP(5) if (PHMASK & (1 << 5)) {
+        pg8::Gemm g{ACT, Wdn0_t, FF, FF, FF, 0, 0}; pg8::StaticOrder S; S.init(MREAL, DM, G, bx);
         EpiResid E{HB, HA, nullptr};
-        pg8::gemm_phase(lds, g, S, E);
-    }
-    grid.sync();
-    if (PHMASK & (1 << 6)) {
-        int t_ = threadIdx.x; asm volatile("" : "+v"(t_)); const int tid = t_, lane = tid & 63; (void)tid; (void)lane;
+        pg8::gemm_phase(lds, g, S, E, wave);
+        { const int t_ = fresh_tid(wave); meta_gemm<3>(ACT + (size_t)MREAL * FF, FF, Wdn0_t, DM, FF, gw, NGW, t_ & 63, nullptr, HA, nullptr, nullptr, HB); }
+    }
+    xcd_barrier(xbar);
+    REP(6) if (PHMASK & (1 << 6)) {
+        const int t_ = fresh_tid(wave); const int tid = t_, lane = tid & 63; (void)tid; (void)lane;
         f32x4 wv[4];
 #pragma unroll
         for (int j = 0; j < 4; ++j) wv[j] = *(const f32x4*)(P.ssm_nw + lane * 16 + 4 * j);
@@ -525,15 +646,15 @@
             }
         }
     }
-    grid.sync();
-    if (PHMASK & (1 << 7)) {
+    xcd_barrier(xbar);
+    REP(7) if (PHMASK & (1 << 7)) {
         pg8::Gemm g{UX, BW1, 256, UXLD, 256, (size_t)NCH * UXLD, (size_t)256 * 256}; pg8::BatchOrder S{G, bx};
         EpiS E{Sst};
-        pg8::gemm_phase(lds, g, S, E);
-    }
-    grid.sync();
-    if (PHMASK & 256) {
-        int t_ = threadIdx.x; asm volatile("" : "+v"(t_)); const int tid = t_, lane = tid & 63; (void)tid; (void)lane;
+        pg8::gemm_phase(lds, g, S, E, wave);
+    }
+    xcd_barrier(xbar);
+    REP(8) if (PHMASK & 256) {
+        const int t_ = fresh_tid(wave); const int tid = t_, lane = tid & 63; (void)tid; (void)lane;
       if (tid < 256) {
         const int item = bx * 256 + tid;
         if (item < NB * 64 * 64) {
@@ -557,33 +678,34 @@
         }
       }
     }
-    grid.sync();
-    if (PHMASK & (1 << 9)) {
+    xcd_barrier(xbar);
+    REP(9) if (PHMASK & (1 << 9)) {
         pg8::Gemm g{UX, BW2, UXLD, UXLD, UXLD, (size_t)NCH * UXLD, (size_t)256 * UXLD}; pg8::BatchOrder S{G, bx};
         EpiY E{UX, P.dsk, Yb};
-        pg8::gemm_phase(lds, g, S, E);
-    }
-    grid.sync();
-    if (PHMASK & (1 << 10)) {
+        pg8::gemm_phase(lds, g, S, E, wave);
+    }
+    xcd_barrier(xbar);
+    REP(10) if (PHMASK & (1 << 10)) {
         pg8::Gemm g{Yb, Wglu_t, DM, DM, DM, 0, 0}; pg8::StaticOrder S; S.init(MREAL, 2 * DM, G, bx);
         EpiGLU E{HA, HB, SS3};
-        pg8::gemm_phase(lds, g, S, E);
-    }
-    grid.sync();
-    if (PHMASK & (1 << 11)) {
+        pg8::gemm_phase(lds, g, S, E, wave);
+    }
+    xcd_barrier(xbar);
+    REP(11) if (PHMASK & (1 << 11)) {
         pg8::Gemm g{HB, Wup1_t, DM, DM, DM, 0, 0}; pg8::StaticOrder S; S.init(MREAL, FF, G, bx);
         EpiUp<32> E{SS3, ACT};
-        pg8::gemm_phase(lds, g, S, E);
-    }
-    grid.sync();
-    if (PHMASK & (1 << 12)) {
+        pg8::gemm_phase(lds, g, S, E, wave);
+    }
+    xcd_barrier(xbar);
+    REP(12) if (PHMASK & (1 << 12)) {
         pg8::Gemm g{ACT, Wdn1_t, FF, FF, FF, 0, 0}; pg8::StaticOrder S; S.init(MREAL, DM, G, bx);
         EpiResid E{HB, HA, SS4};
-        pg8::gemm_phase(lds, g, S, E);
-    }
-    grid.sync();
-    if (PHMASK & (1 << 13)) {
-        int t_ = threadIdx.x; asm volatile("" : "+v"(t_)); const int tid = t_, lane = tid & 63; (void)tid; (void)lane;
+        pg8::gemm_phase(lds, g, S, E, wave);
+    }
+    xcd_barrier(xbar);
+    for (int xs_ = 0; xs_ < XSYNC; ++xs_) xcd_barrier(xbar);
+    REP(13) if (PHMASK & (1 << 13)) {
+        const int t_ = fresh_tid(wave); const int tid = t_, lane = tid & 63; (void)tid; (void)lane;
       for (int m = gw; m < MREAL; m += NGW) {
         const float sl = (lane < 16) ? SS4[(size_t)m * 16 + lane] : 0.f;
         const float rs = 1.0f / sqrtf(wave_sum(sl) * (1.0f / DM) + EPS);
@@ -615,6 +737,7 @@
     p.ssm_nw = (const float*)d_in[6]; p.lre = (const float*)d_in[7]; p.lim = (const float*)d_in[8]; p.logdt = (const float*)d_in[9]; p.bre = (const float*)d_in[10]; p.bim = (const float*)d_in[11];
     p.cre = (const float*)d_in[12]; p.cim = (const float*)d_in[13]; p.dsk = (const float*)d_in[14]; p.wglu = (const float*)d_in[15]; p.mlp_nw = (const float*)d_in[16]; p.wup = (const float*)d_in[17];
     p.wdn = (const float*)d_in[18]; p.fnw = (const float*)d_in[19]; p.out = (float*)d_out; p.ws = (unsigned char*)d_ws;
+    if (hipMemsetAsync((char*)d_ws + WS_CTL, 0, XCD_BAR_WORDS * 4, stream) != hipSuccess) { fprintf(stderr, "kernel_launch: memset failed\n"); return; }
     void* args[] = {&p};
     hipError_t e = hipLaunchCooperativeKernel((const void*)fwd_kernel, dim3(grid), dim3(512), args, LDS_BYTES, stream);
     if (e != hipSuccess) fprintf(stderr, "cooperative launch failed: %s (grid %d)\n", hipGetErrorString(e), grid);
```

Result: faster. 3.434 ms (-10.7%).
